# Kernel tuning notes

Measured on AMD Instinct MI355X. Metric: run time of the kernel, lower is better.

The kernel has to match this reference:

```python
"""One inference step of a bidirectional hybrid diffusion / flow-matching trunk (DEPTH layers), run for
(i) a context pass over new requests and (ii) a denoising step over noisy latent tokens, with shared weights.

Layer l (sandwich RMSNorm, adaLN shift/scale/gate from SiLU(cond) @ w_mod[l]):
  even l: one combined input projection -> [bidirectional chunked GLA heads | windowed GQA heads with sink]
          -> concatenated -> one output projection
  odd  l: multi-head latent attention (low-rank q / kv, decoupled 2-D rotary key)
  every l: squared-ReLU MLP (hidden 4*D_MODEL)
Context tokens are modulated by c_ctx and read only context tokens; latent tokens read all context tokens
(and, for GLA, start each direction's scan from that direction's final context state).

Inputs:
  x_prompt       (BATCH, SEQ, D_MODEL)
  x_sample       (DEC_BATCH, DEC_SEQ, D_MODEL)
  state_gla_fwd  (DEC_BATCH, N_AB, H_A, DK_A, DV_A)   final forward context scan state per even layer
  state_gla_bwd  (DEC_BATCH, N_AB, H_A, DK_A, DV_A)   final backward context scan state per even layer
  cache_swa_k    (DEC_BATCH, N_AB, PAST_LEN, KV_B, D_B) context keys of windowed GQA (no rotary)
  cache_swa_v    (DEC_BATCH, N_AB, PAST_LEN, KV_B, D_B) context values of windowed GQA
  cache_mla_ckv  (DEC_BATCH, N_C, PAST_LEN, KV_LORA)  normalised compressed context kv latent per odd layer
  cache_mla_kr   (DEC_BATCH, N_C, PAST_LEN, ROPE_C)   decoupled context key (no rotary) per odd layer
  c              (DEC_BATCH, D_MODEL), c_ctx (D_MODEL,), then weights.
Output tuple:
  (y_prompt (BATCH, SEQ, D_MODEL), y_sample (DEC_BATCH, DEC_SEQ, D_MODEL),
   new_state_gla_fwd (BATCH, N_AB, H_A, DK_A, DV_A), new_state_gla_bwd (BATCH, N_AB, H_A, DK_A, DV_A),
   new_cache_swa_k (BATCH, N_AB, SEQ, KV_B, D_B), new_cache_swa_v (BATCH, N_AB, SEQ, KV_B, D_B),
   new_cache_mla_ckv (BATCH, N_C, SEQ, KV_LORA), new_cache_mla_kr (BATCH, N_C, SEQ, ROPE_C))
"""
import jax
import jax.numpy as jnp
from jax import lax

D_MODEL = 1024
BATCH = 16
SEQ = 256
DEPTH = 4
DEC_BATCH = 2
DEC_SEQ = 1024
PAST_LEN = 512

GRID_W = 64
N_AB = (DEPTH + 1) // 2
N_C = DEPTH // 2
D_FF = 4 * D_MODEL
EPS = 1e-6
ROPE_BASE = 10000.0
Q_BLOCK = 128
H_A = 4
DK_A = D_MODEL // 16
DV_A = D_MODEL // 8
GK_RANK = 16
GATE_NORM = 16.0
GLA_CHUNK = 64
H_B = 8
KV_B = 2
G_B = H_B // KV_B
D_B = 64
WINDOW = 128
WIN_BLOCK = 128
AB_SPLITS = (H_A * DK_A, H_A * DK_A, H_A * DV_A, H_A * DV_A, 2 * GK_RANK, H_B * D_B, KV_B * D_B, KV_B * D_B)
AB_IN = 2 * H_A * DK_A + 2 * H_A * DV_A + 2 * GK_RANK + H_B * D_B + 2 * KV_B * D_B
MIX_AB = H_A * DV_A + H_B * D_B
H_C = 16
NOPE_C = 64
ROPE_C = 32
V_C = 64
Q_LORA = 384
KV_LORA = 256
DOWN_C = Q_LORA + KV_LORA + ROPE_C


def rmsnorm(x, g):
    xf = x.astype(jnp.float32)
    y = xf * lax.rsqrt(jnp.mean(xf * xf, axis=-1, keepdims=True) + EPS)
    return (y * g.astype(jnp.float32)).astype(x.dtype)


def split_last(x, sizes):
    out, o = [], 0
    for s in sizes:
        out.append(x[..., o:o + s])
        o += s
    return out


def rope_2d(x, rows, cols):
    hd = x.shape[-1]
    nf = hd // 4
    inv = ROPE_BASE ** (-jnp.arange(nf, dtype=jnp.float32) / nf)
    ang = jnp.stack([rows[:, None] * inv, cols[:, None] * inv], axis=1)
    ang = ang.reshape((ang.shape[0],) + (1,) * (x.ndim - 3) + (2, nf))
    cos, sin = jnp.cos(ang), jnp.sin(ang)
    xr = x.astype(jnp.float32).reshape(x.shape[:-1] + (2, 2, nf))
    x1, x2 = xr[..., 0, :], xr[..., 1, :]
    out = jnp.stack([x1 * cos - x2 * sin, x1 * sin + x2 * cos], axis=-2)
    return out.reshape(x.shape).astype(x.dtype)


def adaln(cvec, w_mod, b_mod):
    m = jax.nn.silu(cvec) @ w_mod + b_mod
    m = m.reshape(cvec.shape[0], 1, 6, D_MODEL)
    return [m[:, :, i] for i in range(6)]


def pre(x, g, shift, scale):
    return rmsnorm(x, g) * (1 + scale) + shift


def post(x, out, g, gate):
    return x + gate * rmsnorm(out, g)


def sq_relu_mlp(h, w1, w2):
    return jnp.square(jax.nn.relu(h @ w1)) @ w2


def gla_chunked(q, k, v, g, s0):
    B, L, H, _ = q.shape
    dv = v.shape[-1]
    nc = L // GLA_CHUNK

    def chunks(a):
        return a.astype(jnp.float32).reshape(B, nc, GLA_CHUNK, H, a.shape[-1]).transpose(1, 0, 3, 2, 4)

    causal = jnp.tril(jnp.ones((GLA_CHUNK, GLA_CHUNK), dtype=bool))

    def step(s, inp):
        qc, kc, vc, gc = inp
        b = jnp.cumsum(gc, axis=2)
        o_inter = jnp.einsum('bhtd,bhde->bhte', qc * jnp.exp(b), s)
        diff = b[:, :, :, None, :] - b[:, :, None, :, :]
        decay = jnp.exp(jnp.where(causal[:, :, None], diff, -jnp.inf))
        att = jnp.einsum('bhtsd,bhsd->bhts', qc[:, :, :, None, :] * decay, kc)
        o_intra = jnp.einsum('bhts,bhse->bhte', att, vc)
        b_last = b[:, :, -1:, :]
        s_new = jnp.exp(b_last[:, :, 0, :])[..., None] * s + jnp.einsum('bhsd,bhse->bhde', kc * jnp.exp(b_last - b), vc)
        return s_new, o_inter + o_intra

    s_fin, o = lax.scan(step, s0.astype(jnp.float32), (chunks(q), chunks(k), chunks(v), chunks(g)))
    o = o.transpose(1, 0, 3, 2, 4).reshape(B, L, H, dv)
    return o, s_fin


def dense_attn(q, k, v, scale, sink=None):
    B, Lq, KV, G, d = q.shape
    nb = Lq // Q_BLOCK
    qb = q.reshape(B, nb, Q_BLOCK, KV, G, d).transpose(1, 0, 2, 3, 4, 5)

    def block(qblk):
        s = jnp.einsum('bqkgd,bskd->bkgqs', qblk, k).astype(jnp.float32) * scale
        if sink is not None:
            sk = jnp.broadcast_to(sink.astype(jnp.float32).reshape(1, KV, G, 1, 1), s.shape[:-1] + (1,))
            p = jax.nn.softmax(jnp.concatenate([sk, s], axis=-1), axis=-1)[..., 1:]
        else:
            p = jax.nn.softmax(s, axis=-1)
        return jnp.einsum('bkgqs,bskd->bqkgd', p.astype(v.dtype), v)

    o = lax.map(block, qb)
    return o.transpose(1, 0, 2, 3, 4, 5).reshape(B, Lq, KV, G, v.shape[-1])


def banded_attn(q, k, v, k_ctx, v_ctx, scale, sink):
    B, L, KV, G, d = q.shape
    W = WIN_BLOCK
    nb = L // W
    Lc = k_ctx.shape[1]
    qb = q.reshape(B, nb, W, KV, G, d)

    def band(a):
        ap = jnp.pad(a, ((0, 0), (W, W), (0, 0), (0, 0))).reshape(B, nb + 2, W, KV, a.shape[-1])
        return jnp.concatenate([ap[:, :-2], ap[:, 1:-1], ap[:, 2:]], axis=2)

    kb, vb = band(k), band(v)
    qi = jnp.arange(L).reshape(nb, W)
    ki = jnp.arange(nb)[:, None] * W - W + jnp.arange(3 * W)[None, :]
    mask = (ki[:, None, :] >= 0) & (ki[:, None, :] < L) & (jnp.abs(qi[:, :, None] - ki[:, None, :]) <= WINDOW)
    s_loc = jnp.einsum('bnqkgd,bnskd->bnkgqs', qb, kb).astype(jnp.float32) * scale
    s_loc = jnp.where(mask[None, :, None, None], s_loc, -jnp.inf)
    s_ctx = jnp.einsum('bnqkgd,bckd->bnkgqc', qb, k_ctx).astype(jnp.float32) * scale
    s_sink = jnp.broadcast_to(sink.astype(jnp.float32).reshape(1, 1, KV, G, 1, 1), s_ctx.shape[:-1] + (1,))
    p = jax.nn.softmax(jnp.concatenate([s_sink, s_ctx, s_loc], axis=-1), axis=-1)
    p_ctx = p[..., 1:1 + Lc].astype(v.dtype)
    p_loc = p[..., 1 + Lc:].astype(v.dtype)
    o = jnp.einsum('bnkgqc,bckd->bnqkgd', p_ctx, v_ctx) + jnp.einsum('bnkgqs,bnskd->bnqkgd', p_loc, vb)
    return o.reshape(B, L, KV, G, v.shape[-1])


def mixer_ab(h, w_in, w_gk_f, b_gk_f, w_gk_b, b_gk_b, g_gla, sink, w_out, ctx=None, pos=None):
    B, L, _ = h.shape
    q_a, k_a, v_a, g_a, gk_lo, q_b, k_b, v_b = split_last(h @ w_in, AB_SPLITS)
    q_a = q_a.reshape(B, L, H_A, DK_A) * (DK_A ** -0.5)
    k_a = k_a.reshape(B, L, H_A, DK_A)
    v_a = v_a.reshape(B, L, H_A, DV_A)

    def log_decay(lo, w, b):
        return (jax.nn.log_sigmoid((lo @ w + b).astype(jnp.float32)) / GATE_NORM).reshape(B, L, H_A, DK_A)

    ld_f = log_decay(gk_lo[..., :GK_RANK], w_gk_f, b_gk_f)
    ld_b = log_decay(gk_lo[..., GK_RANK:], w_gk_b, b_gk_b)
    if ctx is None:
        s0_f = jnp.zeros((B, H_A, DK_A, DV_A), jnp.float32)
        s0_b = jnp.zeros((B, H_A, DK_A, DV_A), jnp.float32)
    else:
        s0_f, s0_b, k_ctx, v_ctx = ctx
    rev = lambda a: jnp.flip(a, axis=1)
    o_fwd, s_fwd = gla_chunked(q_a, k_a, v_a, ld_f, s0_f)
    o_bwd, s_bwd = gla_chunked(rev(q_a), rev(k_a), rev(v_a), rev(ld_b), s0_b)
    o_gla = (o_fwd + rev(o_bwd)).astype(h.dtype)
    o_gla = rmsnorm(o_gla, g_gla) * jax.nn.silu(g_a.reshape(B, L, H_A, DV_A))

    q_b = q_b.reshape(B, L, H_B, D_B)
    k_b = k_b.reshape(B, L, KV_B, D_B)
    v_b = v_b.reshape(B, L, KV_B, D_B)
    scale = D_B ** -0.5
    sink_g = sink.reshape(KV_B, G_B)
    if ctx is None:
        o_swa = dense_attn(q_b.reshape(B, L, KV_B, G_B, D_B), k_b, v_b, scale, sink_g)
        new = (s_fwd.astype(h.dtype), s_bwd.astype(h.dtype), k_b, v_b)
    else:
        rows, cols = pos
        q_b = rope_2d(q_b, rows, cols)
        k_b = rope_2d(k_b, rows, cols)
        o_swa = banded_attn(q_b.reshape(B, L, KV_B, G_B, D_B), k_b, v_b, k_ctx, v_ctx, scale, sink_g)
        new = None
    out = jnp.concatenate([o_gla.reshape(B, L, H_A * DV_A), o_swa.reshape(B, L, H_B * D_B)], axis=-1) @ w_out
    return out, new


def mla_expand(c_kv, k_rope, w_ukv):
    B, L, _ = c_kv.shape
    kv = (c_kv @ w_ukv).reshape(B, L, H_C, NOPE_C + V_C)
    k = jnp.concatenate([kv[..., :NOPE_C], jnp.broadcast_to(k_rope[:, :, None, :], (B, L, H_C, ROPE_C))], axis=-1)
    return k, kv[..., NOPE_C:]


def mixer_c(h, w_down, g_q, g_kv, w_uq, w_ukv, w_o, ctx=None, pos=None):
    B, L, _ = h.shape
    c_q, c_kv, k_rope = split_last(h @ w_down, (Q_LORA, KV_LORA, ROPE_C))
    q = (rmsnorm(c_q, g_q) @ w_uq).reshape(B, L, H_C, NOPE_C + ROPE_C)
    c_kv = rmsnorm(c_kv, g_kv)
    if ctx is None:
        k, v = mla_expand(c_kv, k_rope, w_ukv)
        new = (c_kv, k_rope)
    else:
        rows, cols = pos
        q = jnp.concatenate([q[..., :NOPE_C], rope_2d(q[..., NOPE_C:], rows, cols)], axis=-1)
        k, v = mla_expand(c_kv, rope_2d(k_rope, rows, cols), w_ukv)
        ckv_ctx, kr_ctx = ctx
        k_c, v_c = mla_expand(ckv_ctx, kr_ctx, w_ukv)
        k = jnp.concatenate([k_c, k], axis=1)
        v = jnp.concatenate([v_c, v], axis=1)
        new = None
    o = dense_attn(q[:, :, :, None, :], k, v, (NOPE_C + ROPE_C) ** -0.5)
    return o.reshape(B, L, H_C * V_C) @ w_o, new


def setup_inputs(seed: int = 0) -> dict:
    key = jax.random.key(seed)
    ks = jax.random.split(key, 32)

    def nrm(k, shape, scale):
        return jax.random.normal(k, shape, jnp.float32) * scale

    return {
        'x_prompt': nrm(ks[0], (BATCH, SEQ, D_MODEL), 1.0),
        'x_sample': nrm(ks[1], (DEC_BATCH, DEC_SEQ, D_MODEL), 1.0),
        'state_gla_fwd': nrm(ks[2], (DEC_BATCH, N_AB, H_A, DK_A, DV_A), 0.5),
        'state_gla_bwd': nrm(ks[3], (DEC_BATCH, N_AB, H_A, DK_A, DV_A), 0.5),
        'cache_swa_k': nrm(ks[4], (DEC_BATCH, N_AB, PAST_LEN, KV_B, D_B), 1.0),
        'cache_swa_v': nrm(ks[5], (DEC_BATCH, N_AB, PAST_LEN, KV_B, D_B), 1.0),
        'cache_mla_ckv': nrm(ks[6], (DEC_BATCH, N_C, PAST_LEN, KV_LORA), 1.0),
        'cache_mla_kr': nrm(ks[7], (DEC_BATCH, N_C, PAST_LEN, ROPE_C), 1.0),
        'c': nrm(ks[8], (DEC_BATCH, D_MODEL), 1.0),
        'c_ctx': nrm(ks[9], (D_MODEL,), 1.0),
        'w_mod': nrm(ks[10], (DEPTH, D_MODEL, 6 * D_MODEL), 0.5 * D_MODEL ** -0.5),
        'b_mod': nrm(ks[11], (DEPTH, 6 * D_MODEL), 0.02),
        'g_norm': 1.0 + nrm(ks[12], (DEPTH, 4, D_MODEL), 0.05),
        'w_ff1': nrm(ks[13], (DEPTH, D_MODEL, D_FF), D_MODEL ** -0.5),
        'w_ff2': nrm(ks[14], (DEPTH, D_FF, D_MODEL), D_FF ** -0.5),
        'w_in_ab': nrm(ks[15], (N_AB, D_MODEL, AB_IN), D_MODEL ** -0.5),
        'w_gk_f': nrm(ks[16], (N_AB, GK_RANK, H_A * DK_A), GK_RANK ** -0.5),
        'b_gk_f': nrm(ks[17], (N_AB, H_A * DK_A), 0.1),
        'w_gk_b': nrm(ks[18], (N_AB, GK_RANK, H_A * DK_A), GK_RANK ** -0.5),
        'b_gk_b': nrm(ks[19], (N_AB, H_A * DK_A), 0.1),
        'g_gla': 1.0 + nrm(ks[20], (N_AB, DV_A), 0.05),
        'swa_sink': nrm(ks[21], (N_AB, H_B), 0.5),
        'w_out_ab': nrm(ks[22], (N_AB, MIX_AB, D_MODEL), MIX_AB ** -0.5),
        'w_mla_down': nrm(ks[23], (N_C, D_MODEL, DOWN_C), D_MODEL ** -0.5),
        'g_mla_q': 1.0 + nrm(ks[24], (N_C, Q_LORA), 0.05),
        'g_mla_kv': 1.0 + nrm(ks[25], (N_C, KV_LORA), 0.05),
        'w_mla_uq': nrm(ks[26], (N_C, Q_LORA, H_C * (NOPE_C + ROPE_C)), Q_LORA ** -0.5),
        'w_mla_ukv': nrm(ks[27], (N_C, KV_LORA, H_C * (NOPE_C + V_C)), KV_LORA ** -0.5),
        'w_mla_o': nrm(ks[28], (N_C, H_C * V_C, D_MODEL), (H_C * V_C) ** -0.5),
    }


def reference(x_prompt, x_sample, state_gla_fwd, state_gla_bwd, cache_swa_k, cache_swa_v, cache_mla_ckv,
              cache_mla_kr, c, c_ctx, w_mod, b_mod, g_norm, w_ff1, w_ff2, w_in_ab, w_gk_f, b_gk_f, w_gk_b,
              b_gk_b, g_gla, swa_sink, w_out_ab, w_mla_down, g_mla_q, g_mla_kv, w_mla_uq, w_mla_ukv, w_mla_o):
    n_rows = x_sample.shape[1] // GRID_W
    rows = jnp.repeat(jnp.arange(n_rows, dtype=jnp.float32), GRID_W)
    cols = jnp.tile(jnp.arange(GRID_W, dtype=jnp.float32), n_rows)
    pos = (rows, cols)

    xp, xs = x_prompt, x_sample
    st_f, st_b, sk, sv, ckv, ckr = [], [], [], [], [], []
    for l in range(DEPTH):
        mp = adaln(c_ctx[None, :], w_mod[l], b_mod[l])
        ms = adaln(c, w_mod[l], b_mod[l])
        g = g_norm[l]
        hp = pre(xp, g[0], mp[0], mp[1])
        hs = pre(xs, g[0], ms[0], ms[1])
        i = l // 2
        if l % 2 == 0:
            wts = (w_in_ab[i], w_gk_f[i], b_gk_f[i], w_gk_b[i], b_gk_b[i], g_gla[i], swa_sink[i], w_out_ab[i])
            op, (s_f, s_b, k_c, v_c) = mixer_ab(hp, *wts)
            os_, _ = mixer_ab(hs, *wts, ctx=(state_gla_fwd[:, i], state_gla_bwd[:, i], cache_swa_k[:, i], cache_swa_v[:, i]), pos=pos)
            st_f.append(s_f)
            st_b.append(s_b)
            sk.append(k_c)
            sv.append(v_c)
        else:
            wts = (w_mla_down[i], g_mla_q[i], g_mla_kv[i], w_mla_uq[i], w_mla_ukv[i], w_mla_o[i])
            op, (c_kv, k_r) = mixer_c(hp, *wts)
            os_, _ = mixer_c(hs, *wts, ctx=(cache_mla_ckv[:, i], cache_mla_kr[:, i]), pos=pos)
            ckv.append(c_kv)
            ckr.append(k_r)
        xp = post(xp, op, g[1], mp[2])
        xs = post(xs, os_, g[1], ms[2])
        xp = post(xp, sq_relu_mlp(pre(xp, g[2], mp[3], mp[4]), w_ff1[l], w_ff2[l]), g[3], mp[5])
        xs = post(xs, sq_relu_mlp(pre(xs, g[2], ms[3], ms[4]), w_ff1[l], w_ff2[l]), g[3], ms[5])

    new_state_gla_fwd = jnp.stack(st_f, axis=1)
    new_state_gla_bwd = jnp.stack(st_b, axis=1)
    new_cache_swa_k = jnp.stack(sk, axis=1)
    new_cache_swa_v = jnp.stack(sv, axis=1)
    new_cache_mla_ckv = jnp.stack(ckv, axis=1)
    new_cache_mla_kr = jnp.stack(ckr, axis=1)
    return (xp, xs, new_state_gla_fwd, new_state_gla_bwd, new_cache_swa_k, new_cache_swa_v, new_cache_mla_ckv, new_cache_mla_kr)
```

## Files before the change

kernel.hip:

```cpp
#include <hip/hip_runtime.h>
#include <hip/hip_cooperative_groups.h>
#include <cstdio>
#include <cstdint>
namespace cg = cooperative_groups;

#ifndef MK_ONE_LAUNCH
#define MK_ONE_LAUNCH 1
#endif

#define LAS __attribute__((address_space(3)))
typedef unsigned short bf16_t;
typedef short bf16x8 __attribute__((ext_vector_type(8)));
typedef float f32x4 __attribute__((ext_vector_type(4)));
typedef float f32x2 __attribute__((ext_vector_type(2)));
typedef unsigned u32x4 __attribute__((ext_vector_type(4)));
typedef unsigned u32x2 __attribute__((ext_vector_type(2)));

constexpr int D = 1024, TP = 4096, TS = 2048, T = TP + TS, FF = 4096;
constexpr int NPROJ = 2336, NPROJ_PAD = 2560, NDOWN = 672, NDOWN_PAD = 768;
constexpr int C_QA = 0, C_KA = 256, C_VA = 512, C_GA = 1024, C_LO = 1536, C_QB = 1568, C_KB = 2080, C_VB = 2208;
constexpr float EPS = 1e-6f;
constexpr int NTHREADS = 512, NWAVES = 8;
constexpr int LDS_BYTES = 147456;

constexpr size_t O_X = 0, O_SF = 6291456, O_SB = 7340032, O_CK = 8388608, O_CV = 9437184, O_CKV = 10485760, O_CKR = 12582912;

constexpr size_t MiB = 1u << 20;
constexpr size_t WS_WFF1 = 0, WS_WFF2 = 32 * MiB, WS_WIN = 64 * MiB, WS_WOUT = 74 * MiB, WS_WDOWN = 78 * MiB, WS_WUQ = 81 * MiB,
                 WS_WUKV = 84 * MiB, WS_WO = 86 * MiB, WS_MOD = 90 * MiB, WS_TAB = 91 * MiB, WS_CSK = 92 * MiB, WS_CSV = 93 * MiB,
                 WS_H = 94 * MiB, WS_MIX = 106 * MiB, WS_OUT = 118 * MiB, WS_U = 166 * MiB, WS_PROJ = 214 * MiB, WS_CTL = 250 * MiB;
constexpr size_t CTL_BYTES = 16384;
constexpr size_t WS_LOC = WS_U, WS_DEC = WS_U + 24 * MiB;
constexpr size_t WS_Q = WS_U, WS_KVX = WS_U + 18 * MiB;
constexpr size_t WS_DOWN = WS_PROJ, WS_CQ = WS_PROJ + 18 * MiB, WS_CKV = WS_PROJ + 23 * MiB, WS_KR = WS_PROJ + 27 * MiB;
constexpr size_t OUT_SPLIT = (size_t)T * D;
constexpr size_t DOWN_SPLIT = (WS_DOWN - WS_OUT) / 4;

__device__ __forceinline__ unsigned f2bf(float f) { unsigned u = __builtin_bit_cast(unsigned, f); return (u + 0x7fffu + ((u >> 16) & 1u)) >> 16; }
__device__ __forceinline__ unsigned pk2(float lo, float hi) { return f2bf(lo) | (f2bf(hi) << 16); }
__device__ __forceinline__ float bf2f(unsigned short b) { return __builtin_bit_cast(float, (unsigned)b << 16); }
__device__ __forceinline__ float bflo(unsigned w) { return __builtin_bit_cast(float, w << 16); }
__device__ __forceinline__ float bfhi(unsigned w) { return __builtin_bit_cast(float, w & 0xffff0000u); }
__device__ __forceinline__ void unpack8(const u32x4 v, float* f) {
    f[0] = bflo(v.x); f[1] = bfhi(v.x); f[2] = bflo(v.y); f[3] = bfhi(v.y); f[4] = bflo(v.z); f[5] = bfhi(v.z); f[6] = bflo(v.w); f[7] = bfhi(v.w);
}
__device__ __forceinline__ u32x4 pack8(const float* f) { u32x4 o; o.x = pk2(f[0], f[1]); o.y = pk2(f[2], f[3]); o.z = pk2(f[4], f[5]); o.w = pk2(f[6], f[7]); return o; }
__device__ __forceinline__ float wave_sum(float v) {
#pragma unroll
    for (int o = 1; o < 64; o <<= 1) v += __shfl_xor(v, o);
    return v;
}
__device__ __forceinline__ float silu_f(float x) { return x / (1.f + __expf(-x)); }

namespace pg8 {
constexpr int BM = 256, BK = 64, HALF = 128, HTB = HALF * BK * 2, NXCD = 8, WGM = 8;
__host__ __device__ __forceinline__ int lds_byte(int r, int c) { const int st = (r >> 4) * 2 + (c >> 5), rr = r & 15, cc = c & 31, ob = rr * 64 + cc * 2; return st * 1024 + (ob ^ (((ob >> 9) & 1) << 5)); }
__host__ __device__ __forceinline__ void stage_rc(int b, int& R, int& C) { const int st = b / 1024, sb = b % 1024, swz = sb ^ (((sb >> 9) & 1) << 5); R = (st >> 1) * 16 + swz / 64; C = (st & 1) * 32 + (swz % 64) / 2; }
__host__ __device__ __forceinline__ int perm32(int rho) { const int n = rho >> 4, i = rho & 15; return 8 * (i >> 2) + 4 * n + (i & 3); }

struct Unit { int pm, pn; };
struct Gemm { const bf16_t* A; const bf16_t* Bt; int M, N, K, lda, ldb, npn, a_split; };

struct StaticOrder {
    int nM, nN, nwg, G, c;
    __device__ void init(int M, int N, int G_, int c_) { nM = M / BM; nN = N / BM; nwg = nM * nN; G = G_; c = c_; }
    __device__ bool next(int i, Unit& u) const {
        const long L = (long)i * G + c; if (L >= nwg) return false;
        int wgid = (int)L; { const int q = nwg / NXCD, r = nwg % NXCD, xcd = wgid % NXCD, off = wgid / NXCD; wgid = (xcd < r ? xcd * (q + 1) : r * (q + 1) + (xcd - r) * q) + off; }
        const int nig = WGM * nN, gid = wgid / nig, fm = gid * WGM, gsz = (nM - fm) < WGM ? (nM - fm) : WGM;
        u.pm = fm + ((wgid % nig) % gsz); u.pn = (wgid % nig) / gsz; return true;
    }
};

__device__ __forceinline__ unsigned cvt_pk_bf16(float lo, float hi) { unsigned r; asm volatile("v_cvt_pk_bf16_f32 %0, %1, %2" : "=v"(r) : "v"(lo), "v"(hi)); return r; }

template <int ACT  > struct EpiBf16 {
    static constexpr bool PERM = true;
    bf16_t* O; int ldc;
    __device__ __forceinline__ void operator()(const f32x4 (&acc)[2][2][4][2], const Unit& u, int wr, int wc, int fr, int fq) const {
        const int row0 = u.pm * BM + wr * 64 + fr, col0 = u.pn * BM + wc * 32 + 8 * fq;
#pragma unroll
        for (int ai = 0; ai < 2; ++ai)
#pragma unroll
            for (int m = 0; m < 4; ++m) { __builtin_amdgcn_sched_barrier(0); bf16_t* rowp = O + (size_t)(row0 + ai * HALF + m * 16) * ldc + col0;
#pragma unroll
                for (int bj = 0; bj < 2; ++bj) { f32x4 v0 = acc[ai][bj][m][0], v1 = acc[ai][bj][m][1];
                    if (ACT == 1) {
#pragma unroll
                        for (int j = 0; j < 4; ++j) { float a = fmaxf(v0[j], 0.f), b = fmaxf(v1[j], 0.f); v0[j] = a * a; v1[j] = b * b; } }
                    u32x4 w; w.x = cvt_pk_bf16(v0[0], v0[1]); w.y = cvt_pk_bf16(v0[2], v0[3]); w.z = cvt_pk_bf16(v1[0], v1[1]); w.w = cvt_pk_bf16(v1[2], v1[3]);
                    *(u32x4*)(rowp + bj * HALF) = w; } }
    }
};
struct EpiProj {
    static constexpr bool PERM = true;
    bf16_t* O; float* outp; int li;
    __device__ __forceinline__ void operator()(const f32x4 (&acc)[2][2][4][2], const Unit& u, int wr, int wc, int fr, int fq) const {
        const int row0 = u.pm * BM + wr * 64 + fr, col0 = u.pn * BM + wc * 32 + 8 * fq;
#pragma unroll
        for (int ai = 0; ai < 2; ++ai)
#pragma unroll
            for (int m = 0; m < 4; ++m) { __builtin_amdgcn_sched_barrier(0); const int row = row0 + ai * HALF + m * 16; bf16_t* rowp = O + (size_t)row * NPROJ_PAD + col0;
#pragma unroll
                for (int bj = 0; bj < 2; ++bj) { const f32x4 v0 = acc[ai][bj][m][0], v1 = acc[ai][bj][m][1];
                    u32x4 w; w.x = cvt_pk_bf16(v0[0], v0[1]); w.y = cvt_pk_bf16(v0[2], v0[3]); w.z = cvt_pk_bf16(v1[0], v1[1]); w.w = cvt_pk_bf16(v1[2], v1[3]);
                    *(u32x4*)(rowp + bj * HALF) = w;
                    const int col = col0 + bj * HALF;
                    if (row < TP && col >= C_KB && col < NPROJ) {
                        const int b = row >> 8, t = row & 255;
                        float* dst = outp + ((col < C_VB) ? (O_CK - C_KB) : (O_CV - C_VB)) + ((size_t)((b * 2 + li) * 256 + t)) * 128 + col;
                        *(f32x4*)dst = v0; *(f32x4*)(dst + 4) = v1; } } }
    }
};
struct EpiF32 {
    static constexpr bool PERM = true;
    float* O; int ldc; int npn; size_t split_stride;
    __device__ __forceinline__ void operator()(const f32x4 (&acc)[2][2][4][2], const Unit& u, int wr, int wc, int fr, int fq) const {
        const int s = u.pn / npn, pn = u.pn - s * npn;
        float* base = O + (size_t)s * split_stride;
        const int row0 = u.pm * BM + wr * 64 + fr, col0 = pn * BM + wc * 32 + 8 * fq;
#pragma unroll
        for (int ai = 0; ai < 2; ++ai)
#pragma unroll
            for (int m = 0; m < 4; ++m) { __builtin_amdgcn_sched_barrier(0); float* rowp = base + (size_t)(row0 + ai * HALF + m * 16) * ldc + col0;
#pragma unroll
                for (int bj = 0; bj < 2; ++bj) { *(f32x4*)(rowp + bj * HALF) = acc[ai][bj][m][0]; *(f32x4*)(rowp + bj * HALF + 4) = acc[ai][bj][m][1]; } }
    }
};

template <class Epi, class Sched>
__device__ __forceinline__ void gemm_phase(LAS unsigned char* lds, const Gemm g, const Sched& S, const Epi& E, const int tid) {
    const int wid = __builtin_amdgcn_readfirstlane(tid >> 6), lane = tid & 63, wr = wid >> 2, wc = wid & 3, fr = lane & 15, fq = lane >> 4;
    const int K = g.K, nt = K / BK;
    unsigned voffA[2], voffB[2];
#pragma unroll
    for (int i = 0; i < 2; ++i) { int R, C; stage_rc(tid * 16 + i * 8192, R, C); const int Rb = Epi::PERM ? ((R & ~31) + perm32(R & 31)) : R;
        voffA[i] = (unsigned)(R * g.lda + C) * 2u; voffB[i] = (unsigned)(Rb * g.ldb + C) * 2u; }
    const size_t kstep = (size_t)(BK * 2);
    const size_t hstepA = (size_t)HALF * g.lda * 2, hstepB = (size_t)HALF * g.ldb * 2;
    const size_t tstepA = 2 * hstepA, tstepB = 2 * hstepB;
    const unsigned ldsw = (unsigned)wid * 1024u;
    const int aoff = lds_byte(wr * 64 + fr, fq * 8), boff = lds_byte(wc * 32 + fr, fq * 8);
#define PG8_SA(b, h) (((b) * 2 + (h)) * HTB)
#define PG8_SB(b, h) ((4 + (b) * 2 + (h)) * HTB)
#define PG8_STAGE(bufoff, gbase, voff) do { _Pragma("unroll") for (int _i = 0; _i < 2; ++_i) \
        __builtin_amdgcn_global_load_lds((const unsigned*)((const char*)(gbase) + (voff)[_i]), (LAS unsigned*)(lds + (bufoff) + ldsw + _i * 8192), 16, 0, 0); } while (0)
#define PG8_LDA(dst, b, h) do { _Pragma("unroll") for (int m = 0; m < 4; ++m) _Pragma("unroll") for (int k = 0; k < 2; ++k) dst[m][k] = *(const LAS bf16x8*)(lds + PG8_SA(b, h) + aoff + m * 2048 + k * 1024); } while (0)
#define PG8_LDB(dst, b, h) do { _Pragma("unroll") for (int n = 0; n < 2; ++n) _Pragma("unroll") for (int k = 0; k < 2; ++k) dst[n][k] = *(const LAS bf16x8*)(lds + PG8_SB(b, h) + boff + n * 2048 + k * 1024); } while (0)
#define PG8_MMA(ai, bj, At, Bt) do { __builtin_amdgcn_s_setprio(1); _Pragma("unroll") for (int m = 0; m < 4; ++m) _Pragma("unroll") for (int n = 0; n < 2; ++n) _Pragma("unroll") for (int k = 0; k < 2; ++k) \
        acc[ai][bj][m][n] = __builtin_amdgcn_mfma_f32_16x16x32_bf16(Bt[n][k], At[m][k], acc[ai][bj][m][n], 0, 0, 0); __builtin_amdgcn_s_setprio(0); } while (0)
#define PG8_WAIT_V(n) asm volatile("s_waitcnt vmcnt(" #n ")" ::: "memory")
#define PG8_WAIT_L(n) asm volatile("s_waitcnt lgkmcnt(" #n ")" ::: "memory")
#define PG8_BAR __builtin_amdgcn_s_barrier()
#define PG8_SCHED __builtin_amdgcn_sched_barrier(0)
#define PG8_UA(u) ((const char*)g.A + (size_t)(u).pm * tstepA + (size_t)((u).pn / g.npn) * (size_t)g.a_split * 2)
#define PG8_UB(u) ((const char*)g.Bt + (size_t)(u).pn * tstepB)
    Unit cur, nxt; int ui = 0;
    if (!S.next(0, cur)) return;
    f32x4 acc[2][2][4][2];
#pragma unroll
    for (int a = 0; a < 2; ++a)
#pragma unroll
        for (int b = 0; b < 2; ++b)
#pragma unroll
            for (int m = 0; m < 4; ++m)
#pragma unroll
                for (int n = 0; n < 2; ++n) acc[a][b][m][n] = (f32x4){0.f, 0.f, 0.f, 0.f};
    bf16x8 At[4][2], B0[2][2], B1[2][2];
    const char* cA = PG8_UA(cur); const char* cB = PG8_UB(cur);
    PG8_STAGE(PG8_SB(0, 0), cB, voffB); PG8_STAGE(PG8_SB(0, 1), cB + hstepB, voffB); PG8_STAGE(PG8_SA(0, 0), cA, voffA); PG8_STAGE(PG8_SA(0, 1), cA + hstepA, voffA);
    if (wr == 1) PG8_BAR;
    PG8_WAIT_V(2); PG8_BAR;
    PG8_STAGE(PG8_SB(1, 0), cB + kstep, voffB); PG8_STAGE(PG8_SA(1, 0), cA + kstep, voffA); PG8_STAGE(PG8_SB(1, 1), cB + hstepB + kstep, voffB);
    PG8_WAIT_V(6); PG8_BAR;
    for (;;) {
        const bool has_next = S.next(ui + 1, nxt);
        const char* nA = has_next ? PG8_UA(nxt) : cA; const char* nB = has_next ? PG8_UB(nxt) : cB;
        for (int t = 0; t < nt; t += 2) {
            const bool last = (t == nt - 2);
            const char* a1 = cA + (size_t)(t + 1) * kstep;
            const char* a2 = last ? nA : cA + (size_t)(t + 2) * kstep; const char* b2 = last ? nB : cB + (size_t)(t + 2) * kstep;
            const char* a3 = a2 + kstep; const char* b3 = b2 + kstep;
            PG8_LDB(B0, 0, 0); PG8_LDB(B1, 0, 1); PG8_SCHED; PG8_LDA(At, 0, 0); PG8_STAGE(PG8_SA(1, 1), a1 + hstepA, voffA);
            PG8_WAIT_V(8); PG8_WAIT_L(0); PG8_BAR; PG8_MMA(0, 0, At, B0); PG8_MMA(0, 1, At, B1); PG8_BAR; PG8_SCHED;
            PG8_LDA(At, 0, 1); PG8_STAGE(PG8_SB(0, 0), b2, voffB); PG8_STAGE(PG8_SB(0, 1), b2 + hstepB, voffB); PG8_STAGE(PG8_SA(0, 0), a2, voffA);
            PG8_WAIT_V(8); PG8_WAIT_L(0); PG8_BAR; PG8_MMA(1, 0, At, B0); PG8_MMA(1, 1, At, B1); PG8_BAR; PG8_SCHED;
            PG8_LDB(B0, 1, 0); PG8_LDB(B1, 1, 1); PG8_SCHED; PG8_LDA(At, 1, 0); PG8_STAGE(PG8_SA(0, 1), a2 + hstepA, voffA);
            PG8_WAIT_V(8); PG8_WAIT_L(0); PG8_BAR; PG8_MMA(0, 0, At, B0); PG8_MMA(0, 1, At, B1); PG8_BAR; PG8_SCHED;
            PG8_LDA(At, 1, 1); PG8_STAGE(PG8_SB(1, 0), b3, voffB); PG8_STAGE(PG8_SB(1, 1), b3 + hstepB, voffB); PG8_STAGE(PG8_SA(1, 0), a3, voffA);
            PG8_WAIT_V(8); PG8_WAIT_L(0); PG8_BAR; PG8_MMA(1, 0, At, B0); PG8_MMA(1, 1, At, B1); PG8_BAR; PG8_SCHED;
        }
        if (wr == 0) PG8_BAR;
        E(acc, cur, wr, wc, fr, fq);
        if (!has_next) break;
#pragma unroll
        for (int a = 0; a < 2; ++a)
#pragma unroll
            for (int b = 0; b < 2; ++b)
#pragma unroll
                for (int m = 0; m < 4; ++m)
#pragma unroll
                    for (int n = 0; n < 2; ++n) acc[a][b][m][n] = (f32x4){0.f, 0.f, 0.f, 0.f};
        cur = nxt; cA = nA; cB = nB; ++ui;
        if (wr == 1) PG8_BAR;
    }
    PG8_WAIT_V(0);
    PG8_BAR;
#undef PG8_SA
#undef PG8_SB
#undef PG8_STAGE
#undef PG8_LDA
#undef PG8_LDB
#undef PG8_MMA
#undef PG8_WAIT_V
#undef PG8_WAIT_L
#undef PG8_BAR
#undef PG8_SCHED
#undef PG8_UA
#undef PG8_UB
}
}

struct Args { const float* in[29]; float* out; unsigned char* ws; int ph_lo, ph_hi; };
struct Ctx { unsigned char* ws; float* out; int z, tid, bid, G; };

#define MFMA16(a, b, c) __builtin_amdgcn_mfma_f32_16x16x32_bf16((a), (b), (c), 0, 0, 0)

__device__ __forceinline__ void transpose_item(const float* W, int K, int N, bf16_t* WT, int npad, int ksub, LAS float* scr, int item, int lane) {
    const int nblk = N / 32, kb = item / nblk, nb = item % nblk, k0 = 64 * kb, n0 = 32 * nb;
#pragma unroll 8
    for (int i = 0; i < 32; ++i) { const int kk = 2 * i + (lane >> 5); scr[kk * 33 + (lane & 31)] = W[(size_t)(k0 + kk) * N + n0 + (lane & 31)]; }
    asm volatile("s_waitcnt lgkmcnt(0)" ::: "memory");
    const int c = lane & 7;
    const int ks = k0 / ksub, kin = k0 - ks * ksub;
    bf16_t* dbase = WT + (size_t)ks * npad * ksub + kin + 8 * c;
#pragma unroll
    for (int j = 0; j < 4; ++j) { const int n = (lane >> 3) + 8 * j; const LAS float* s = scr + (8 * c) * 33 + n;
        u32x4 o; o.x = pk2(s[0 * 33], s[1 * 33]); o.y = pk2(s[2 * 33], s[3 * 33]); o.z = pk2(s[4 * 33], s[5 * 33]); o.w = pk2(s[6 * 33], s[7 * 33]);
        *(u32x4*)(dbase + (size_t)(n0 + n) * ksub) = o; }
    asm volatile("s_waitcnt lgkmcnt(0)" ::: "memory");
}

struct MatDesc { const float* W; bf16_t* WT; int K, N, npad, ksub, items; };
__device__ __forceinline__ MatDesc get_mat(const Args& a, const Ctx& cx, int mi) {
    MatDesc m; unsigned char* ws = cx.ws;
    if (mi < 4)       { m.W = a.in[13 + cx.z] + (size_t)mi * D * FF; m.WT = (bf16_t*)(ws + WS_WFF1) + (size_t)mi * FF * D; m.K = D; m.N = FF; m.npad = FF; m.ksub = D; }
    else if (mi < 8)  { const int l = mi - 4; m.W = a.in[14 + cx.z] + (size_t)l * FF * D; m.WT = (bf16_t*)(ws + WS_WFF2) + (size_t)l * FF * D; m.K = FF; m.N = D; m.npad = D; m.ksub = FF / 2; }
    else if (mi < 10) { const int i = mi - 8; m.W = a.in[15 + cx.z] + (size_t)i * D * NPROJ; m.WT = (bf16_t*)(ws + WS_WIN) + (size_t)i * NPROJ_PAD * D; m.K = D; m.N = NPROJ; m.npad = NPROJ_PAD; m.ksub = D; }
    else if (mi < 12) { const int i = mi - 10; m.W = a.in[22 + cx.z] + (size_t)i * D * D; m.WT = (bf16_t*)(ws + WS_WOUT) + (size_t)i * D * D; m.K = D; m.N = D; m.npad = D; m.ksub = D / 2; }
    else if (mi < 14) { const int i = mi - 12; m.W = a.in[23 + cx.z] + (size_t)i * D * NDOWN; m.WT = (bf16_t*)(ws + WS_WDOWN) + (size_t)i * NDOWN_PAD * D; m.K = D; m.N = NDOWN; m.npad = NDOWN_PAD; m.ksub = D / 2; }
    else if (mi < 16) { const int i = mi - 14; m.W = a.in[26 + cx.z] + (size_t)i * 384 * 1536; m.WT = (bf16_t*)(ws + WS_WUQ) + (size_t)i * 1536 * 384; m.K = 384; m.N = 1536; m.npad = 1536; m.ksub = 384; }
    else if (mi < 18) { const int i = mi - 16; m.W = a.in[27 + cx.z] + (size_t)i * 256 * 2048; m.WT = (bf16_t*)(ws + WS_WUKV) + (size_t)i * 2048 * 256; m.K = 256; m.N = 2048; m.npad = 2048; m.ksub = 256; }
    else              { const int i = mi - 18; m.W = a.in[28 + cx.z] + (size_t)i * D * D; m.WT = (bf16_t*)(ws + WS_WO) + (size_t)i * D * D; m.K = D; m.N = D; m.npad = D; m.ksub = D / 2; }
    m.items = (m.K / 64) * (m.N / 32);
    return m;
}

__device__ __forceinline__ void prologue(const Args& a, const Ctx& cx, LAS unsigned char* lds) {
    const int tid = cx.tid, lane = tid & 63, wave = tid >> 6, G = cx.G, bid = cx.bid;
    unsigned char* ws = cx.ws;
    {
        LAS float* sc = (LAS float*)lds;
        LAS float* red = (LAS float*)(lds + 12288);
        for (int i = tid; i < 3 * D; i += NTHREADS) { const int g = i >> 10, k = i & 1023; const float v = (g == 0) ? a.in[9 + cx.z][k] : a.in[8 + cx.z][(g - 1) * D + k]; sc[i] = silu_f(v); }
        __syncthreads();
        float* MOD = (float*)(ws + WS_MOD);
        for (int it = bid; it < 4 * 48; it += G) {
            const int l = it / 48, jb = it % 48, jq = tid & 31, kg = tid >> 5, j = jb * 128 + jq * 4;
            const float* wp = a.in[10 + cx.z] + ((size_t)l * D + kg * 64) * 6144 + j;
            f32x4 a0 = {0.f, 0.f, 0.f, 0.f}, a1 = a0, a2 = a0;
#pragma unroll 8
            for (int k = 0; k < 64; ++k) { const f32x4 w = *(const f32x4*)(wp + (size_t)k * 6144); const int kk = kg * 64 + k;
                a0 += w * sc[kk]; a1 += w * sc[D + kk]; a2 += w * sc[2 * D + kk]; }
#pragma unroll
            for (int e = 0; e < 4; ++e) { red[(kg * 3 + 0) * 128 + jq * 4 + e] = a0[e]; red[(kg * 3 + 1) * 128 + jq * 4 + e] = a1[e]; red[(kg * 3 + 2) * 128 + jq * 4 + e] = a2[e]; }
            __syncthreads();
            if (tid < 384) { const int g = tid >> 7, jj = tid & 127; float s = 0.f;
#pragma unroll
                for (int q = 0; q < 16; ++q) s += red[(q * 3 + g) * 128 + jj];
                MOD[((size_t)l * 3 + g) * 6144 + jb * 128 + jj] = s + a.in[11 + cx.z][(size_t)l * 6144 + jb * 128 + jj]; }
            __syncthreads();
        }
    }
    __syncthreads();
    {
        LAS float* scr = (LAS float*)(lds + wave * 16384);
        const int gw = bid * NWAVES + wave, NGW = G * NWAVES;
        int base = 0;
        for (int mi = 0; mi < 20; ++mi) {
            const MatDesc m = get_mat(a, cx, mi);
            int first = (gw - base) % NGW; if (first < 0) first += NGW;
            for (int it = first; it < m.items; it += NGW) transpose_item(m.W, m.K, m.N, m.WT, m.npad, m.ksub, scr, it, lane);
            base += m.items;
        }
    }
    {
        const size_t gt = (size_t)bid * NTHREADS + tid, NGT = (size_t)G * NTHREADS;
        for (int i = 0; i < 2; ++i) {
            u32x4* z1 = (u32x4*)((bf16_t*)(ws + WS_WIN) + (size_t)i * NPROJ_PAD * D + (size_t)NPROJ * D);
            for (size_t x = gt; x < (size_t)(NPROJ_PAD - NPROJ) * D / 8; x += NGT) z1[x] = (u32x4){0u, 0u, 0u, 0u};
            for (int ks = 0; ks < 2; ++ks) {
                u32x4* z2 = (u32x4*)((bf16_t*)(ws + WS_WDOWN) + (size_t)i * NDOWN_PAD * D + (size_t)ks * NDOWN_PAD * (D / 2) + (size_t)NDOWN * (D / 2));
                for (size_t x = gt; x < (size_t)(NDOWN_PAD - NDOWN) * (D / 2) / 8; x += NGT) z2[x] = (u32x4){0u, 0u, 0u, 0u}; }
        }
        f32x2* tab64 = (f32x2*)(ws + WS_TAB); f32x2* tab32 = tab64 + 64 * 16;
        for (size_t x = gt; x < 64 * 16; x += NGT) { const int pos = (int)x >> 4, f = (int)x & 15; const float inv = powf(10000.f, -(float)f / 16.f); const float ang = (float)pos * inv; tab64[x] = (f32x2){cosf(ang), sinf(ang)}; }
        for (size_t x = gt; x < 64 * 8; x += NGT) { const int pos = (int)x >> 3, f = (int)x & 7; const float inv = powf(10000.f, -(float)f / 8.f); const float ang = (float)pos * inv; tab32[x] = (f32x2){cosf(ang), sinf(ang)}; }
        bf16_t* csk = (bf16_t*)(ws + WS_CSK); bf16_t* csv = (bf16_t*)(ws + WS_CSV);
        for (size_t x = gt; x < (size_t)2 * 2 * 512 * 128 / 4; x += NGT) {
            const size_t e = x * 4; const int b = (int)(e / (2 * 65536)), i = (int)(e / 65536) & 1; const size_t r = e % 65536;
            const size_t d = ((size_t)(i * 2 + b)) * 65536 + r;
            const f32x4 k = *(const f32x4*)(a.in[4 + cx.z] + e), v = *(const f32x4*)(a.in[5 + cx.z] + e);
            *(u32x2*)(csk + d) = (u32x2){pk2(k[0], k[1]), pk2(k[2], k[3])};
            *(u32x2*)(csv + d) = (u32x2){pk2(v[0], v[1]), pk2(v[2], v[3])};
        }
    }
}

__device__ __forceinline__ int mod_group(int r) { return r < TP ? 0 : 1 + ((r - TP) >> 10); }

__device__ __forceinline__ void pre_rows(const Args& a, const Ctx& cx, int l) {
    const int lane = cx.tid & 63, gw = cx.bid * NWAVES + (cx.tid >> 6), NGW = cx.G * NWAVES;
    const float* MOD = (const float*)(cx.ws + WS_MOD) + (size_t)l * 3 * 6144;
    const float* gA = a.in[12 + cx.z] + (size_t)l * 4 * D;
    bf16_t* H = (bf16_t*)(cx.ws + WS_H);
    for (int r = gw; r < T; r += NGW) {
        const float* xr = (r < TP) ? a.in[0 + cx.z] + (size_t)r * D : a.in[1 + cx.z] + (size_t)(r - TP) * D;
        const float* m = MOD + (size_t)mod_group(r) * 6144;
        f32x4 v[4]; float s = 0.f;
#pragma unroll
        for (int j = 0; j < 4; ++j) { v[j] = *(const f32x4*)(xr + lane * 4 + 256 * j); s += v[j][0] * v[j][0] + v[j][1] * v[j][1] + v[j][2] * v[j][2] + v[j][3] * v[j][3]; }
        const float rstd = rsqrtf(wave_sum(s) * (1.f / D) + EPS);
#pragma unroll
        for (int j = 0; j < 4; ++j) { const int c = lane * 4 + 256 * j;
            const f32x4 g = *(const f32x4*)(gA + c), sh = *(const f32x4*)(m + c), scl = *(const f32x4*)(m + D + c);
            const f32x4 h = v[j] * rstd * g * (scl + 1.f) + sh;
            *(u32x2*)(H + (size_t)r * D + c) = (u32x2){pk2(h[0], h[1]), pk2(h[2], h[3])}; }
    }
}

__device__ __forceinline__ void post_rows(const Args& a, const Ctx& cx, bool x_from_input, const float* gate_base  , const float* gB,
                                          bool has_next, const float* gC, const float* shift_base, const float* scale_base) {
    const int lane = cx.tid & 63, gw = cx.bid * NWAVES + (cx.tid >> 6), NGW = cx.G * NWAVES;
    const float* OUT = (const float*)(cx.ws + WS_OUT);
    bf16_t* H = (bf16_t*)(cx.ws + WS_H);
    for (int r = gw; r < T; r += NGW) {
        const float* xr = x_from_input ? ((r < TP) ? a.in[0 + cx.z] + (size_t)r * D : a.in[1 + cx.z] + (size_t)(r - TP) * D) : cx.out + (size_t)r * D;
        const size_t mg = (size_t)mod_group(r) * 6144;
        f32x4 o[4], x[4]; float s = 0.f;
#pragma unroll
        for (int j = 0; j < 4; ++j) { const int c = lane * 4 + 256 * j;
            o[j] = *(const f32x4*)(OUT + (size_t)r * D + c) + *(const f32x4*)(OUT + OUT_SPLIT + (size_t)r * D + c);
            x[j] = *(const f32x4*)(xr + c);
            s += o[j][0] * o[j][0] + o[j][1] * o[j][1] + o[j][2] * o[j][2] + o[j][3] * o[j][3]; }
        const float rstd = rsqrtf(wave_sum(s) * (1.f / D) + EPS);
        float s2 = 0.f;
#pragma unroll
        for (int j = 0; j < 4; ++j) { const int c = lane * 4 + 256 * j;
            const f32x4 g = *(const f32x4*)(gB + c), gt = *(const f32x4*)(gate_base + mg + c);
            x[j] = x[j] + gt * (o[j] * rstd * g);
            *(f32x4*)(cx.out + (size_t)r * D + c) = x[j];
            s2 += x[j][0] * x[j][0] + x[j][1] * x[j][1] + x[j][2] * x[j][2] + x[j][3] * x[j][3]; }
        if (has_next) {
            const float rstd2 = rsqrtf(wave_sum(s2) * (1.f / D) + EPS);
#pragma unroll
            for (int j = 0; j < 4; ++j) { const int c = lane * 4 + 256 * j;
                const f32x4 g = *(const f32x4*)(gC + c), sh = *(const f32x4*)(shift_base + mg + c), scl = *(const f32x4*)(scale_base + mg + c);
                const f32x4 h = x[j] * rstd2 * g * (scl + 1.f) + sh;
                *(u32x2*)(H + (size_t)r * D + c) = (u32x2){pk2(h[0], h[1]), pk2(h[2], h[3])}; }
        }
    }
}

__device__ __forceinline__ void mla_mid(const Args& a, const Ctx& cx, int i) {
    const int lane = cx.tid & 63, gw = cx.bid * NWAVES + (cx.tid >> 6), NGW = cx.G * NWAVES;
    const float* DOWN = (const float*)(cx.ws + WS_OUT);
    bf16_t* CQ = (bf16_t*)(cx.ws + WS_CQ); bf16_t* CKV = (bf16_t*)(cx.ws + WS_CKV); bf16_t* KR = (bf16_t*)(cx.ws + WS_KR);
    const float* gq = a.in[24 + cx.z] + (size_t)i * 384; const float* gkv = a.in[25 + cx.z] + (size_t)i * 256;
    const f32x2* tab32 = (const f32x2*)(cx.ws + WS_TAB) + 64 * 16;
    for (int r = gw; r < T + 1024; r += NGW) {
        if (r < T) {
            const float* dr = DOWN + (size_t)r * NDOWN_PAD;
            float q[6]; float s = 0.f;
#pragma unroll
            for (int j = 0; j < 6; ++j) { q[j] = dr[lane + 64 * j] + dr[DOWN_SPLIT + lane + 64 * j]; s += q[j] * q[j]; }
            const float rq = rsqrtf(wave_sum(s) * (1.f / 384.f) + EPS);
#pragma unroll
            for (int j = 0; j < 6; ++j) CQ[(size_t)r * 384 + lane + 64 * j] = (bf16_t)f2bf(q[j] * rq * gq[lane + 64 * j]);
            float kv[4]; s = 0.f;
#pragma unroll
            for (int j = 0; j < 4; ++j) { kv[j] = dr[384 + lane + 64 * j] + dr[DOWN_SPLIT + 384 + lane + 64 * j]; s += kv[j] * kv[j]; }
            const float rk = rsqrtf(wave_sum(s) * (1.f / 256.f) + EPS);
#pragma unroll
            for (int j = 0; j < 4; ++j) { const float v = kv[j] * rk * gkv[lane + 64 * j]; CKV[(size_t)r * 256 + lane + 64 * j] = (bf16_t)f2bf(v);
                if (r < TP) { const int b = r >> 8, t = r & 255; cx.out[O_CKV + ((size_t)((b * 2 + i) * 256 + t)) * 256 + lane + 64 * j] = v; } }
            if (lane < 32) {
                const float kr = dr[640 + lane] + dr[DOWN_SPLIT + 640 + lane];
                if (r < TP) { const int b = r >> 8, t = r & 255; cx.out[O_CKR + ((size_t)((b * 2 + i) * 256 + t)) * 32 + lane] = kr; KR[(size_t)r * 32 + lane] = (bf16_t)f2bf(kr); }
                else {
                    const int t = (r - TP) & 1023, half = lane >> 4, p = (lane >> 3) & 1, f = lane & 7, pos = half ? (t & 63) : (t >> 6);
                    const float other = dr[640 + (lane ^ 8)] + dr[DOWN_SPLIT + 640 + (lane ^ 8)];
                    const f32x2 cs = tab32[pos * 8 + f];
                    const float v = p ? (other * cs[1] + kr * cs[0]) : (kr * cs[0] - other * cs[1]);
                    KR[(size_t)r * 32 + lane] = (bf16_t)f2bf(v);
                }
            }
        } else {
            const int rr = r - T, b = rr >> 9, j = rr & 511;
            const float* src = a.in[6 + cx.z] + ((size_t)((b * 2 + i) * 512 + j)) * 256;
#pragma unroll
            for (int q = 0; q < 4; ++q) CKV[(size_t)r * 256 + lane + 64 * q] = (bf16_t)f2bf(src[lane + 64 * q]);
            if (lane < 32) KR[(size_t)r * 32 + lane] = (bf16_t)f2bf(a.in[7 + cx.z][((size_t)((b * 2 + i) * 512 + j)) * 32 + lane]);
        }
    }
}

struct KSeg { const bf16_t* K; int kstride; const bf16_t* K2; int k2stride; const bf16_t* V; int vstride; int k_lo, k_hi; int rope; int mask; };
struct AttnArgs { const bf16_t* Q; int qstride; int qpos0; int qrope  ; int nseg; KSeg seg0, seg1;
                  float m0, l0, scale; bf16_t* O; int ostride; const f32x2* tab64; const f32x2* tab32; };

__device__ __forceinline__ u32x4 rope8(const u32x4 own, const u32x4 partner, int p, const f32x2* tab) {
    float a[8], b[8], o[8]; unpack8(own, a); unpack8(partner, b);
#pragma unroll
    for (int e = 0; e < 8; ++e) { const f32x2 cs = tab[e]; o[e] = p ? (b[e] * cs[1] + a[e] * cs[0]) : (a[e] * cs[0] - b[e] * cs[1]); }
    return pack8(o);
}

template <int DQK>
__device__ __forceinline__ void attn_unit(LAS unsigned char* lds, const AttnArgs& A, const int tid) {
    constexpr int QS = DQK + 8, NCH = DQK / 8, NKS = DQK / 32, KCH = 64 * NCH, KPT = (KCH + NTHREADS - 1) / NTHREADS;
    LAS bf16_t* Qs = (LAS bf16_t*)lds;
    LAS bf16_t* Ks = Qs + 128 * QS;
    LAS bf16_t* VT = Ks + 2 * 64 * QS;
    const int lane = tid & 63, w = tid >> 6, fr = lane & 15, fq = lane >> 4;
    const int n0 = (A.seg0.k_hi - A.seg0.k_lo) >> 6, n1 = (A.nseg > 1) ? ((A.seg1.k_hi - A.seg1.k_lo) >> 6) : 0, ntiles = n0 + n1;
    int kkey[KPT], kch[KPT];
#pragma unroll
    for (int i = 0; i < KPT; ++i) { const int c = tid + i * NTHREADS; kkey[i] = c / NCH; kch[i] = c % NCH; }
    const int vkey = tid & 63, vch = tid >> 6;
    u32x4 kr[KPT], kp[KPT], vr; int pf_kt = 0, pf_rope = 0, pf_mask = 0;
#define ATT_PREFETCH(j) do { const bool s0_ = (j) < n0; const KSeg S = s0_ ? A.seg0 : A.seg1; const int kt = s0_ ? (A.seg0.k_lo + 64 * (j)) : (A.seg1.k_lo + 64 * ((j) - n0)); \
        _Pragma("unroll") for (int i = 0; i < KPT; ++i) if (tid + i * NTHREADS < KCH) { const int d0 = kch[i] * 8; \
            if (DQK == 96 && kch[i] >= 8) kr[i] = *(const u32x4*)(S.K2 + (size_t)(kt + kkey[i]) * S.k2stride + (d0 - 64)); \
            else { const bf16_t* src = S.K + (size_t)(kt + kkey[i]) * S.kstride; kr[i] = *(const u32x4*)(src + d0); if (DQK == 64 && S.rope) kp[i] = *(const u32x4*)(src + (d0 ^ 16)); } } \
        vr = *(const u32x4*)(S.V + (size_t)(kt + vkey) * S.vstride + vch * 8); pf_kt = kt; pf_rope = S.rope; pf_mask = S.mask; } while (0)
#define ATT_WRITE(buf) do { LAS bf16_t* Kb = Ks + (buf) * 64 * QS; LAS bf16_t* Vb = VT + (buf) * 64 * 72; \
        _Pragma("unroll") for (int i = 0; i < KPT; ++i) if (tid + i * NTHREADS < KCH) { u32x4 v = kr[i]; \
            if (DQK == 64 && pf_rope) { const int t = pf_kt + kkey[i], ch = kch[i], half = ch >> 2, p = (ch >> 1) & 1, f0 = (ch & 1) * 8, pos = half ? (t & 63) : (t >> 6); v = rope8(v, kp[i], p, A.tab64 + pos * 16 + f0); } \
            *(LAS u32x4*)(Kb + kkey[i] * QS + kch[i] * 8) = v; } \
        { LAS bf16_t* dst = Vb + (vch * 8) * 72 + vkey; const u32x4 v = vr; \
          dst[0 * 72] = (bf16_t)(v.x & 0xffff); dst[1 * 72] = (bf16_t)(v.x >> 16); dst[2 * 72] = (bf16_t)(v.y & 0xffff); dst[3 * 72] = (bf16_t)(v.y >> 16); \
          dst[4 * 72] = (bf16_t)(v.z & 0xffff); dst[5 * 72] = (bf16_t)(v.z >> 16); dst[6 * 72] = (bf16_t)(v.w & 0xffff); dst[7 * 72] = (bf16_t)(v.w >> 16); } } while (0)
    ATT_PREFETCH(0);
    __syncthreads();
    for (int c = tid; c < 128 * NCH; c += NTHREADS) {
        const int qi = c / NCH, ch = c % NCH, d0 = ch * 8;
        const bf16_t* src = A.Q + (size_t)qi * A.qstride;
        u32x4 v = *(const u32x4*)(src + d0);
        const int t = A.qpos0 + qi;
        if (A.qrope == 1) { const int half = ch >> 2, p = (ch >> 1) & 1, f0 = (ch & 1) * 8, pos = half ? (t & 63) : (t >> 6);
            const u32x4 pv = *(const u32x4*)(src + (d0 ^ 16)); v = rope8(v, pv, p, A.tab64 + pos * 16 + f0); }
        else if (A.qrope == 2 && ch >= 8) { const int c2 = ch - 8, half = c2 >> 1, p = c2 & 1, pos = half ? (t & 63) : (t >> 6);
            const u32x4 pv = *(const u32x4*)(src + 64 + ((c2 ^ 1) * 8)); v = rope8(v, pv, p, A.tab32 + pos * 8); }
        *(LAS u32x4*)(Qs + qi * QS + d0) = v;
    }
    ATT_WRITE(0);
    int cur_kt = pf_kt, cur_mask = pf_mask;
    if (ntiles > 1) ATT_PREFETCH(1);
    __syncthreads();
    bf16x8 Qf[NKS];
#pragma unroll
    for (int ks = 0; ks < NKS; ++ks) Qf[ks] = *(const LAS bf16x8*)(Qs + (w * 16 + fr) * QS + ks * 32 + fq * 8);
    float m = A.m0, l = A.l0;
    f32x4 Oa[4];
#pragma unroll
    for (int dt = 0; dt < 4; ++dt) Oa[dt] = (f32x4){0.f, 0.f, 0.f, 0.f};
    const int qp = A.qpos0 + w * 16 + fr;
    for (int j = 0; j < ntiles; ++j) {
        const LAS bf16_t* Kb = Ks + (j & 1) * 64 * QS; const LAS bf16_t* Vb = VT + (j & 1) * 64 * 72;
        f32x4 st[4];
#pragma unroll
        for (int nt = 0; nt < 4; ++nt) { st[nt] = (f32x4){0.f, 0.f, 0.f, 0.f};
#pragma unroll
            for (int ks = 0; ks < NKS; ++ks) { const bf16x8 kf = *(const LAS bf16x8*)(Kb + (nt * 16 + fr) * QS + ks * 32 + fq * 8); st[nt] = MFMA16(kf, Qf[ks], st[nt]); } }
        float mx = -1e30f;
#pragma unroll
        for (int nt = 0; nt < 4; ++nt)
#pragma unroll
            for (int jj = 0; jj < 4; ++jj) { float sc = st[nt][jj] * A.scale;
                if (cur_mask) { const int kpos = cur_kt + nt * 16 + fq * 4 + jj; const int dd = qp - kpos; if (dd > 128 || dd < -128) sc = -1e30f; }
                st[nt][jj] = sc; mx = fmaxf(mx, sc); }
        mx = fmaxf(mx, __shfl_xor(mx, 16)); mx = fmaxf(mx, __shfl_xor(mx, 32));
        const float mn = fmaxf(m, mx), alpha = __expf(m - mn);
        float rs = 0.f;
#pragma unroll
        for (int nt = 0; nt < 4; ++nt)
#pragma unroll
            for (int jj = 0; jj < 4; ++jj) { const float pe = __expf(st[nt][jj] - mn); st[nt][jj] = pe; rs += pe; }
        rs += __shfl_xor(rs, 16); rs += __shfl_xor(rs, 32);
        l = l * alpha + rs; m = mn;
#pragma unroll
        for (int dt = 0; dt < 4; ++dt) Oa[dt] = Oa[dt] * alpha;
#pragma unroll
        for (int kk = 0; kk < 2; ++kk) {
            u32x4 pb; pb.x = pk2(st[2 * kk][0], st[2 * kk][1]); pb.y = pk2(st[2 * kk][2], st[2 * kk][3]); pb.z = pk2(st[2 * kk + 1][0], st[2 * kk + 1][1]); pb.w = pk2(st[2 * kk + 1][2], st[2 * kk + 1][3]);
            const bf16x8 pf = __builtin_bit_cast(bf16x8, pb);
#pragma unroll
            for (int dt = 0; dt < 4; ++dt) {
                const LAS bf16_t* vp = Vb + (dt * 16 + fr) * 72 + 32 * kk + fq * 4;
                const u32x2 v0 = *(const LAS u32x2*)vp, v1 = *(const LAS u32x2*)(vp + 16);
                const u32x4 vv = {v0.x, v0.y, v1.x, v1.y};
                Oa[dt] = MFMA16(__builtin_bit_cast(bf16x8, vv), pf, Oa[dt]);
            }
        }
        if (j + 1 < ntiles) { ATT_WRITE((j + 1) & 1); cur_kt = pf_kt; cur_mask = pf_mask; if (j + 2 < ntiles) ATT_PREFETCH(j + 2); }
        __syncthreads();
    }
#undef ATT_PREFETCH
#undef ATT_WRITE
    const float inv = 1.f / l;
    bf16_t* op = A.O + (size_t)(w * 16 + fr) * A.ostride + fq * 4;
#pragma unroll
    for (int dt = 0; dt < 4; ++dt) *(u32x2*)(op + dt * 16) = (u32x2){pk2(Oa[dt][0] * inv, Oa[dt][1] * inv), pk2(Oa[dt][2] * inv, Oa[dt][3] * inv)};
}

__device__ __forceinline__ void swa_unit(const Args& a, const Ctx& cx, LAS unsigned char* lds, int i, int u) {
    const bf16_t* PROJ = (const bf16_t*)(cx.ws + WS_PROJ); bf16_t* MIX = (bf16_t*)(cx.ws + WS_MIX);
    AttnArgs A;
    A.tab64 = (const f32x2*)(cx.ws + WS_TAB); A.tab32 = A.tab64 + 64 * 16;
    A.qstride = NPROJ_PAD; A.ostride = D; A.scale = 0.125f; A.l0 = 1.f;
    if (u < 128) {
        const int b = u >> 6, hq = (u >> 3) & 7, qt = u & 7, kv = hq >> 2, row0 = TP + b * 1024, q0 = qt * 128;
        A.Q = PROJ + (size_t)(row0 + q0) * NPROJ_PAD + C_QB + hq * 64; A.qpos0 = q0; A.qrope = 1; A.nseg = 2;
        A.m0 = a.in[21 + cx.z][i * 8 + hq];
        const bf16_t* csk = (const bf16_t*)(cx.ws + WS_CSK) + ((size_t)(i * 2 + b)) * 65536 + kv * 64;
        const bf16_t* csv = (const bf16_t*)(cx.ws + WS_CSV) + ((size_t)(i * 2 + b)) * 65536 + kv * 64;
        A.seg0 = KSeg{csk, 128, nullptr, 0, csv, 128, 0, 512, 0, 0};
        const int lo = q0 - 128 < 0 ? 0 : q0 - 128, hi = q0 + 256 > 1024 ? 1024 : q0 + 256;
        A.seg1 = KSeg{PROJ + (size_t)row0 * NPROJ_PAD + C_KB + kv * 64, NPROJ_PAD, nullptr, 0, PROJ + (size_t)row0 * NPROJ_PAD + C_VB + kv * 64, NPROJ_PAD, lo, hi, 1, 1};
        A.O = MIX + (size_t)(row0 + q0) * D + 512 + hq * 64;
    } else {
        const int v = u - 128, b = v >> 4, hq = (v >> 1) & 7, qt = v & 1, kv = hq >> 2, row0 = b * 256, q0 = qt * 128;
        A.Q = PROJ + (size_t)(row0 + q0) * NPROJ_PAD + C_QB + hq * 64; A.qpos0 = q0; A.qrope = 0; A.nseg = 1;
        A.m0 = a.in[21 + cx.z][i * 8 + hq];
        A.seg0 = KSeg{PROJ + (size_t)row0 * NPROJ_PAD + C_KB + kv * 64, NPROJ_PAD, nullptr, 0, PROJ + (size_t)row0 * NPROJ_PAD + C_VB + kv * 64, NPROJ_PAD, 0, 256, 0, 0};
        A.seg1 = A.seg0;
        A.O = MIX + (size_t)(row0 + q0) * D + 512 + hq * 64;
    }
    attn_unit<64>(lds, A, cx.tid);
}

__device__ __forceinline__ void mla_unit(const Args& a, const Ctx& cx, LAS unsigned char* lds, int u) {
    const bf16_t* Q = (const bf16_t*)(cx.ws + WS_Q); const bf16_t* KVX = (const bf16_t*)(cx.ws + WS_KVX); const bf16_t* KR = (const bf16_t*)(cx.ws + WS_KR);
    bf16_t* MIX = (bf16_t*)(cx.ws + WS_MIX);
    AttnArgs A;
    A.tab64 = (const f32x2*)(cx.ws + WS_TAB); A.tab32 = A.tab64 + 64 * 16;
    A.qstride = 1536; A.ostride = D; A.scale = 0.10206207261596577f; A.l0 = 0.f; A.m0 = -1e30f;
    if (u < 256) {
        const int b = u >> 7, h = (u >> 3) & 15, qt = u & 7, row0 = TP + b * 1024, q0 = qt * 128, crow0 = T + b * 512;
        A.Q = Q + (size_t)(row0 + q0) * 1536 + h * 96; A.qpos0 = q0; A.qrope = 2; A.nseg = 2;
        A.seg0 = KSeg{KVX + (size_t)crow0 * 2048 + h * 128, 2048, KR + (size_t)crow0 * 32, 32, KVX + (size_t)crow0 * 2048 + h * 128 + 64, 2048, 0, 512, 0, 0};
        A.seg1 = KSeg{KVX + (size_t)row0 * 2048 + h * 128, 2048, KR + (size_t)row0 * 32, 32, KVX + (size_t)row0 * 2048 + h * 128 + 64, 2048, 0, 1024, 0, 0};
        A.O = MIX + (size_t)(row0 + q0) * D + h * 64;
    } else {
        const int v = u - 256, b = v >> 5, h = (v >> 1) & 15, qt = v & 1, row0 = b * 256, q0 = qt * 128;
        A.Q = Q + (size_t)(row0 + q0) * 1536 + h * 96; A.qpos0 = q0; A.qrope = 0; A.nseg = 1;
        A.seg0 = KSeg{KVX + (size_t)row0 * 2048 + h * 128, 2048, KR + (size_t)row0 * 32, 32, KVX + (size_t)row0 * 2048 + h * 128 + 64, 2048, 0, 256, 0, 0};
        A.seg1 = A.seg0;
        A.O = MIX + (size_t)(row0 + q0) * D + h * 64;
    }
    attn_unit<96>(lds, A, cx.tid);
}

constexpr int GL_G = 0;
constexpr int GL_STF = 32768, GL_STB = 51200;
constexpr int GL_LO = 32768, GL_WF = 40960, GL_WB = 45056, GL_BF = 49152, GL_BB = 49408;
constexpr int GL_QF = 69632, GL_KF = 78848, GL_QB = 88064, GL_KB = 97280;
constexpr int GL_VT = 106496;
constexpr int GL_AF = 124928, GL_AB = 134144;

__device__ __forceinline__ void gla_gates(const Args& a, const Ctx& cx, LAS unsigned char* lds, int i, int tok0, int h) {
    const int tid = cx.tid;
    const bf16_t* PROJ = (const bf16_t*)(cx.ws + WS_PROJ);
    LAS float* LO = (LAS float*)(lds + GL_LO); LAS float* WF = (LAS float*)(lds + GL_WF); LAS float* WB = (LAS float*)(lds + GL_WB);
    LAS float* BF = (LAS float*)(lds + GL_BF); LAS float* BB = (LAS float*)(lds + GL_BB);
    LAS float* Gf = (LAS float*)(lds + GL_G); LAS float* Gb = Gf + 4096;
    { const int t = tid >> 3, j0 = (tid & 7) * 4; const u32x2 v = *(const u32x2*)(PROJ + (size_t)(tok0 + t) * NPROJ_PAD + C_LO + j0);
      LO[t * 32 + j0] = bflo(v.x); LO[t * 32 + j0 + 1] = bfhi(v.x); LO[t * 32 + j0 + 2] = bflo(v.y); LO[t * 32 + j0 + 3] = bfhi(v.y); }
    for (int x = tid; x < 1024; x += NTHREADS) { const int r = x >> 6, d = x & 63;
        WF[x] = a.in[16 + cx.z][((size_t)i * 16 + r) * 256 + h * 64 + d]; WB[x] = a.in[18 + cx.z][((size_t)i * 16 + r) * 256 + h * 64 + d]; }
    if (tid < 64) { BF[tid] = a.in[17 + cx.z][i * 256 + h * 64 + tid]; BB[tid] = a.in[19 + cx.z][i * 256 + h * 64 + tid]; }
    __syncthreads();
    { const int d = tid & 63, tg = tid >> 6;
      LAS float* SEG = (LAS float*)(lds + GL_LO + 8192 + 8192 + 1024);
      float wf[16], wb[16];
#pragma unroll
      for (int r = 0; r < 16; ++r) { wf[r] = WF[r * 64 + d]; wb[r] = WB[r * 64 + d]; }
      const float bfv = BF[d], bbv = BB[d];
      float gf[8], gb[8];
#pragma unroll
      for (int tt = 0; tt < 8; ++tt) { const int t = tg * 8 + tt; float xf = bfv, xb = bbv;
#pragma unroll
          for (int r = 0; r < 16; ++r) { xf += LO[t * 32 + r] * wf[r]; xb += LO[t * 32 + 16 + r] * wb[r]; }
          gf[tt] = (fminf(xf, 0.f) - log1pf(__expf(-fabsf(xf)))) * (1.f / 16.f); gb[tt] = (fminf(xb, 0.f) - log1pf(__expf(-fabsf(xb)))) * (1.f / 16.f); }
#pragma unroll
      for (int tt = 1; tt < 8; ++tt) gf[tt] += gf[tt - 1];
#pragma unroll
      for (int tt = 6; tt >= 0; --tt) gb[tt] += gb[tt + 1];
      SEG[tg * 64 + d] = gf[7]; SEG[512 + tg * 64 + d] = gb[0];
      __syncthreads();
      float offf = 0.f, offb = 0.f;
#pragma unroll
      for (int q = 0; q < 8; ++q) { const float a_ = SEG[q * 64 + d], b_ = SEG[512 + q * 64 + d]; offf += (q < tg) ? a_ : 0.f; offb += (q > tg) ? b_ : 0.f; }
#pragma unroll
      for (int tt = 0; tt < 8; ++tt) { const int t = tg * 8 + tt; Gf[t * 64 + d] = gf[tt] + offf; Gb[t * 64 + d] = gb[tt] + offb; } }
    __syncthreads();
}

__device__ __forceinline__ void gla_load_vt(const bf16_t* PROJ, LAS unsigned char* lds, int tok0, int h, const int tid) {
    const int s = tid & 63, e0 = (tid >> 6) * 16;
    LAS bf16_t* VT = (LAS bf16_t*)(lds + GL_VT);
    const bf16_t* src = PROJ + (size_t)(tok0 + s) * NPROJ_PAD + C_VA + h * 128 + e0;
#pragma unroll
    for (int q = 0; q < 2; ++q) { const u32x4 v = *(const u32x4*)(src + q * 8); LAS bf16_t* dst = VT + (e0 + q * 8) * 72 + s;
        dst[0 * 72] = (bf16_t)(v.x & 0xffff); dst[1 * 72] = (bf16_t)(v.x >> 16); dst[2 * 72] = (bf16_t)(v.y & 0xffff); dst[3 * 72] = (bf16_t)(v.y >> 16);
        dst[4 * 72] = (bf16_t)(v.z & 0xffff); dst[5 * 72] = (bf16_t)(v.z >> 16); dst[6 * 72] = (bf16_t)(v.w & 0xffff); dst[7 * 72] = (bf16_t)(v.w >> 16); }
}

__device__ __forceinline__ void gla_local_unit(const Args& a, const Ctx& cx, LAS unsigned char* lds, int i, int u) {
    const int cg_ = u >> 2, h = u & 3, tok0 = cg_ * 64, tid = cx.tid, lane = tid & 63, w = tid >> 6, fr = lane & 15, fq = lane >> 4;
    const bf16_t* PROJ = (const bf16_t*)(cx.ws + WS_PROJ);
    float* LOC = (float*)(cx.ws + WS_LOC); float* DEC = (float*)(cx.ws + WS_DEC);
    __syncthreads();
    gla_gates(a, cx, lds, i, tok0, h);
    LAS float* Gf = (LAS float*)(lds + GL_G); LAS float* Gb = Gf + 4096;
    LAS bf16_t* KTf = (LAS bf16_t*)(lds + GL_KF); LAS bf16_t* KTb = (LAS bf16_t*)(lds + GL_KB);
    LAS bf16_t* VT = (LAS bf16_t*)(lds + GL_VT);
    { const int s = tid >> 3, d0 = (tid & 7) * 8; const u32x4 kv = *(const u32x4*)(PROJ + (size_t)(tok0 + s) * NPROJ_PAD + C_KA + h * 64 + d0);
      float k[8]; unpack8(kv, k);
#pragma unroll
      for (int e = 0; e < 8; ++e) { const int d = d0 + e;
          KTf[d * 72 + s] = (bf16_t)f2bf(k[e] * __expf(Gf[63 * 64 + d] - Gf[s * 64 + d]));
          KTb[d * 72 + s] = (bf16_t)f2bf(k[e] * __expf(Gb[d] - Gb[s * 64 + d])); } }
    gla_load_vt(PROJ, lds, tok0, h, tid);
    if (tid < 128) { const int dir = tid >> 6, d = tid & 63; DEC[((size_t)(dir * 96 + cg_) * 4 + h) * 64 + d] = __expf(dir ? Gb[d] : Gf[63 * 64 + d]); }
    __syncthreads();
    const int dir = w >> 2, dtile = w & 3;
    const LAS bf16_t* KT = dir ? KTb : KTf;
    bf16x8 af[2];
#pragma unroll
    for (int ks = 0; ks < 2; ++ks) af[ks] = *(const LAS bf16x8*)(KT + (dtile * 16 + fr) * 72 + ks * 32 + fq * 8);
    float* dst = LOC + ((size_t)(dir * 96 + cg_) * 4 + h) * 8192;
#pragma unroll
    for (int et = 0; et < 8; ++et) { f32x4 acc = {0.f, 0.f, 0.f, 0.f};
#pragma unroll
        for (int ks = 0; ks < 2; ++ks) { const bf16x8 bfv = *(const LAS bf16x8*)(VT + (et * 16 + fr) * 72 + ks * 32 + fq * 8); acc = MFMA16(af[ks], bfv, acc); }
#pragma unroll
        for (int j = 0; j < 4; ++j) dst[(dtile * 16 + fq * 4 + j) * 128 + et * 16 + fr] = acc[j]; }
}

__device__ __forceinline__ void gla_out_unit(const Args& a, const Ctx& cx, LAS unsigned char* lds, int i, int u) {
    const int cg_ = u >> 2, h = u & 3, tok0 = cg_ * 64, tid = cx.tid, lane = tid & 63, w = tid >> 6, fr = lane & 15, fq = lane >> 4;
    const bf16_t* PROJ = (const bf16_t*)(cx.ws + WS_PROJ); bf16_t* MIX = (bf16_t*)(cx.ws + WS_MIX);
    const float* LOC = (const float*)(cx.ws + WS_LOC); const float* DEC = (const float*)(cx.ws + WS_DEC);
    __syncthreads();
    gla_gates(a, cx, lds, i, tok0, h);
    LAS float* Gf = (LAS float*)(lds + GL_G); LAS float* Gb = Gf + 4096;
    const bool samp = cg_ >= 64;
    const int b = samp ? (cg_ - 64) >> 4 : cg_ >> 2, c = samp ? (cg_ - 64) & 15 : cg_ & 3, nc = samp ? 16 : 4, cbase = cg_ - c;
    {
        const int d = tid >> 3, e0 = (tid & 7) * 16;
        f32x4 Sf[4], Sb[4];
        if (samp) { const float* s0f = a.in[2 + cx.z] + ((size_t)((b * 2 + i) * 4 + h)) * 8192 + d * 128 + e0; const float* s0b = a.in[3 + cx.z] + ((size_t)((b * 2 + i) * 4 + h)) * 8192 + d * 128 + e0;
#pragma unroll
            for (int q = 0; q < 4; ++q) { Sf[q] = *(const f32x4*)(s0f + q * 4); Sb[q] = *(const f32x4*)(s0b + q * 4); } }
        else {
#pragma unroll
            for (int q = 0; q < 4; ++q) { Sf[q] = (f32x4){0.f, 0.f, 0.f, 0.f}; Sb[q] = Sf[q]; } }
        for (int j = 0; j < c; ++j) { const size_t ix = (size_t)(0 * 96 + cbase + j) * 4 + h; const float dec = DEC[ix * 64 + d]; const float* lp = LOC + ix * 8192 + d * 128 + e0;
#pragma unroll
            for (int q = 0; q < 4; ++q) Sf[q] = Sf[q] * dec + *(const f32x4*)(lp + q * 4); }
        for (int j = nc - 1; j > c; --j) { const size_t ix = (size_t)(1 * 96 + cbase + j) * 4 + h; const float dec = DEC[ix * 64 + d]; const float* lp = LOC + ix * 8192 + d * 128 + e0;
#pragma unroll
            for (int q = 0; q < 4; ++q) Sb[q] = Sb[q] * dec + *(const f32x4*)(lp + q * 4); }
        if (!samp) {
            if (c == nc - 1) { const size_t ix = (size_t)(0 * 96 + cg_) * 4 + h; const float dec = DEC[ix * 64 + d]; const float* lp = LOC + ix * 8192 + d * 128 + e0;
                float* o = cx.out + O_SF + ((size_t)((b * 2 + i) * 4 + h)) * 8192 + d * 128 + e0;
#pragma unroll
                for (int q = 0; q < 4; ++q) *(f32x4*)(o + q * 4) = Sf[q] * dec + *(const f32x4*)(lp + q * 4); }
            if (c == 0) { const size_t ix = (size_t)(1 * 96 + cg_) * 4 + h; const float dec = DEC[ix * 64 + d]; const float* lp = LOC + ix * 8192 + d * 128 + e0;
                float* o = cx.out + O_SB + ((size_t)((b * 2 + i) * 4 + h)) * 8192 + d * 128 + e0;
#pragma unroll
                for (int q = 0; q < 4; ++q) *(f32x4*)(o + q * 4) = Sb[q] * dec + *(const f32x4*)(lp + q * 4); }
        }
        LAS bf16_t* STf = (LAS bf16_t*)(lds + GL_STF); LAS bf16_t* STb = (LAS bf16_t*)(lds + GL_STB);
#pragma unroll
        for (int q = 0; q < 4; ++q)
#pragma unroll
            for (int e = 0; e < 4; ++e) { STf[(e0 + q * 4 + e) * 72 + d] = (bf16_t)f2bf(Sf[q][e]); STb[(e0 + q * 4 + e) * 72 + d] = (bf16_t)f2bf(Sb[q][e]); }
    }
    {
        const int t = tid >> 3, d0 = (tid & 7) * 8;
        const u32x4 qv = *(const u32x4*)(PROJ + (size_t)(tok0 + t) * NPROJ_PAD + C_QA + h * 64 + d0);
        const u32x4 kv = *(const u32x4*)(PROJ + (size_t)(tok0 + t) * NPROJ_PAD + C_KA + h * 64 + d0);
        float q[8], k[8], o1[8], o2[8], o3[8], o4[8]; unpack8(qv, q); unpack8(kv, k);
#pragma unroll
        for (int e = 0; e < 8; ++e) { const float gf = Gf[t * 64 + d0 + e], gb = Gb[t * 64 + d0 + e];
            o1[e] = q[e] * 0.125f * __expf(gf); o2[e] = k[e] * __expf(-gf); o3[e] = q[e] * 0.125f * __expf(gb); o4[e] = k[e] * __expf(-gb); }
        *(LAS u32x4*)((LAS bf16_t*)(lds + GL_QF) + t * 72 + d0) = pack8(o1);
        *(LAS u32x4*)((LAS bf16_t*)(lds + GL_KF) + t * 72 + d0) = pack8(o2);
        *(LAS u32x4*)((LAS bf16_t*)(lds + GL_QB) + t * 72 + d0) = pack8(o3);
        *(LAS u32x4*)((LAS bf16_t*)(lds + GL_KB) + t * 72 + d0) = pack8(o4);
    }
    gla_load_vt(PROJ, lds, tok0, h, tid);
    __syncthreads();
    {
        const int dir = w >> 2, tt = w & 3;
        const LAS bf16_t* Qm = (const LAS bf16_t*)(lds + (dir ? GL_QB : GL_QF)); const LAS bf16_t* Km = (const LAS bf16_t*)(lds + (dir ? GL_KB : GL_KF));
        LAS bf16_t* AT = (LAS bf16_t*)(lds + (dir ? GL_AB : GL_AF));
        bf16x8 af[2];
#pragma unroll
        for (int ks = 0; ks < 2; ++ks) af[ks] = *(const LAS bf16x8*)(Qm + (tt * 16 + fr) * 72 + ks * 32 + fq * 8);
#pragma unroll
        for (int st = 0; st < 4; ++st) { f32x4 acc = {0.f, 0.f, 0.f, 0.f};
#pragma unroll
            for (int ks = 0; ks < 2; ++ks) { const bf16x8 bfv = *(const LAS bf16x8*)(Km + (st * 16 + fr) * 72 + ks * 32 + fq * 8); acc = MFMA16(af[ks], bfv, acc); }
#pragma unroll
            for (int j = 0; j < 4; ++j) { const int t = tt * 16 + fq * 4 + j, s = st * 16 + fr; const bool keep = dir ? (s >= t) : (s <= t);
                AT[t * 72 + s] = (bf16_t)f2bf(keep ? acc[j] : 0.f); } }
    }
    __syncthreads();
    {
        const int tt = w & 3, eg = w >> 2;
        LAS float* OS = (LAS float*)(lds + GL_G);
        const LAS bf16_t* VT = (const LAS bf16_t*)(lds + GL_VT);
        bf16x8 a1[2], a2[2], a3[2], a4[2];
#pragma unroll
        for (int ks = 0; ks < 2; ++ks) { const int off = (tt * 16 + fr) * 72 + ks * 32 + fq * 8;
            a1[ks] = *(const LAS bf16x8*)((const LAS bf16_t*)(lds + GL_QF) + off); a2[ks] = *(const LAS bf16x8*)((const LAS bf16_t*)(lds + GL_AF) + off);
            a3[ks] = *(const LAS bf16x8*)((const LAS bf16_t*)(lds + GL_QB) + off); a4[ks] = *(const LAS bf16x8*)((const LAS bf16_t*)(lds + GL_AB) + off); }
        f32x4 accs[4];
#pragma unroll
        for (int q = 0; q < 4; ++q) { const int et = eg * 4 + q; f32x4 acc = {0.f, 0.f, 0.f, 0.f};
#pragma unroll
            for (int ks = 0; ks < 2; ++ks) { const int off = (et * 16 + fr) * 72 + ks * 32 + fq * 8;
                const bf16x8 b1 = *(const LAS bf16x8*)((const LAS bf16_t*)(lds + GL_STF) + off), b2 = *(const LAS bf16x8*)(VT + off), b3 = *(const LAS bf16x8*)((const LAS bf16_t*)(lds + GL_STB) + off);
                acc = MFMA16(a1[ks], b1, acc); acc = MFMA16(a2[ks], b2, acc); acc = MFMA16(a3[ks], b3, acc); acc = MFMA16(a4[ks], b2, acc); }
            accs[q] = acc; }
#pragma unroll
        for (int q = 0; q < 4; ++q)
#pragma unroll
            for (int j = 0; j < 4; ++j) OS[(tt * 16 + fq * 4 + j) * 128 + (eg * 4 + q) * 16 + fr] = accs[q][j];
    }
    __syncthreads();
    {
        const int t = tid >> 3, e0 = (tid & 7) * 16;
        const LAS float* OS = (const LAS float*)(lds + GL_G);
        float o[16]; float ss = 0.f;
#pragma unroll
        for (int e = 0; e < 16; ++e) { o[e] = OS[t * 128 + e0 + e]; ss += o[e] * o[e]; }
        ss += __shfl_xor(ss, 1); ss += __shfl_xor(ss, 2); ss += __shfl_xor(ss, 4);
        const float rstd = rsqrtf(ss * (1.f / 128.f) + EPS);
        const bf16_t* gp = PROJ + (size_t)(tok0 + t) * NPROJ_PAD + C_GA + h * 128 + e0;
        const float* gg = a.in[20 + cx.z] + i * 128 + e0;
        float gt[16]; unpack8(*(const u32x4*)gp, gt); unpack8(*(const u32x4*)(gp + 8), gt + 8);
#pragma unroll
        for (int e = 0; e < 16; ++e) o[e] = o[e] * rstd * gg[e] * silu_f(gt[e]);
        bf16_t* op = MIX + (size_t)(tok0 + t) * D + h * 128 + e0;
        *(u32x4*)op = pack8(o); *(u32x4*)(op + 8) = pack8(o + 8);
    }
}


#define XB_TMO      128
#define XB_XCNT(j)  (256  + 64 * (j))
#define XB_XSUB(j)  (1280 + 64 * (j))
#define XB_XGEN(j)  (2304 + 64 * (j))
#define XB_TOP      3328
#define XB_TOPGEN   3392
#define XCD_BAR_WORDS 3456
#define XB_SPIN_CAP (1u << 18)
__device__ __forceinline__ unsigned xb_ld(unsigned* p)              { return __hip_atomic_load(p, __ATOMIC_RELAXED, __HIP_MEMORY_SCOPE_AGENT); }
__device__ __forceinline__ unsigned xb_add(unsigned* p, unsigned v) { return __hip_atomic_fetch_add(p, v, __ATOMIC_RELAXED, __HIP_MEMORY_SCOPE_AGENT); }
__device__ __forceinline__ unsigned xb_xcc_id() { return (unsigned)__builtin_amdgcn_s_getreg((3 << 11) | 20) & 0xFu; }
#define XB_SPIN(cond, bar) do { unsigned _sp = 0; while (cond) { __builtin_amdgcn_s_sleep(1); \
    if ((++_sp & 255u) == 0u) { if (xb_ld(&(bar)[XB_TMO])) break; if (_sp > XB_SPIN_CAP) { atomicAdd(&(bar)[XB_TMO], 1u); break; } } } } while (0)
struct XcdBarrier { unsigned* bar; unsigned x; volatile LAS unsigned* st; };
__device__ __forceinline__ XcdBarrier xcd_barrier_post(unsigned* bar, volatile LAS unsigned* st, const int tid) {
    XcdBarrier b; b.bar = bar; b.x = xb_xcc_id(); b.st = st;
    if (tid == 0) (void)xb_add(&bar[XB_XCNT(b.x)], 1u);
    return b;
}
__device__ __forceinline__ void xcd_barrier_complete(unsigned* bar, unsigned x, unsigned& nloc, unsigned& nx) {
    const unsigned G = gridDim.x * gridDim.y * gridDim.z;
    unsigned sum, cnt, mine, sp = 0u;
    for (;;) {
        sum = 0u; cnt = 0u; mine = 0u;
#pragma unroll
        for (unsigned j = 0; j < 16; ++j) { const unsigned c = xb_ld(&bar[XB_XCNT(j)]); sum += c; cnt += (c > 0u) ? 1u : 0u; mine = (j == x) ? c : mine; }
        if (sum == G) break;
        __builtin_amdgcn_s_sleep(1);
        if ((++sp & 255u) == 0u) { if (xb_ld(&bar[XB_TMO])) break; if (sp > XB_SPIN_CAP) { atomicAdd(&bar[XB_TMO], 1u); break; } }
    }
    nloc = mine > 0u ? mine : 1u; nx = cnt > 0u ? cnt : 1u;
}
__device__ __forceinline__ void xcd_barrier(const XcdBarrier& b, const int tid) {
    asm volatile("s_waitcnt vmcnt(0)" ::: "memory");
    __syncthreads();
    if (tid == 0) {
        unsigned* bar = b.bar;
        __builtin_amdgcn_s_waitcnt(0);
        unsigned nloc = b.st[0], nx = b.st[1];
        if (nloc == 0u) { xcd_barrier_complete(bar, b.x, nloc, nx); b.st[0] = nloc; b.st[1] = nx; }
        const unsigned old = xb_add(&bar[XB_XSUB(b.x)], 1u);
        const unsigned gen = old / nloc;
        if (old + 1u == (gen + 1u) * nloc) {
            __builtin_amdgcn_fence(__ATOMIC_RELEASE, "agent");
            asm volatile("s_waitcnt vmcnt(0)" ::: "memory");
            const unsigned og = xb_add(&bar[XB_TOP], 1u);
            const unsigned tg = og / nx;
            if (og + 1u == (tg + 1u) * nx) xb_add(&bar[XB_TOPGEN], 1u);
            else XB_SPIN(xb_ld(&bar[XB_TOPGEN]) == tg, bar);
            __builtin_amdgcn_fence(__ATOMIC_ACQUIRE, "agent");
            xb_add(&bar[XB_XGEN(b.x)], 1u);
            asm volatile("s_waitcnt vmcnt(0)" ::: "memory");
        } else {
            XB_SPIN(xb_ld(&bar[XB_XGEN(b.x)]) == gen, bar);
            __builtin_amdgcn_fence(__ATOMIC_ACQUIRE, "agent");
            asm volatile("s_waitcnt vmcnt(0)" ::: "memory");
        }
    }
    __syncthreads();
}

enum { K_PRO = 0, K_PRE, K_G1, K_A1, K_A2, K_DOWN, K_MID, K_UQKV, K_MLA, K_OUTP, K_POST1, K_FF1, K_FF2, K_POST2 };
constexpr int N_PHASES = 2 + 2 * 8 + 2 * 9;
#ifndef EN_MASK
#define EN_MASK 0xFFFFFFFFu
#endif
#define ENB(k) (((EN_MASK) >> (k)) & 1u)
#ifndef DUP_MASK
#define DUP_MASK 0u
#endif
#ifndef BAR_REPS
#define BAR_REPS 1
#endif

__global__ void __launch_bounds__(NTHREADS, 2) mega_fwd(Args args) {
    extern __shared__ __attribute__((aligned(16))) unsigned char lds_raw[];
    LAS unsigned char* lds = (LAS unsigned char*)lds_raw;
    const int lo = args.ph_lo, hi = args.ph_hi;
    const int wave_s = __builtin_amdgcn_readfirstlane((int)(threadIdx.x >> 6));
#define MY_TID(dst) do { int _l; asm volatile("v_mbcnt_lo_u32_b32 %0, -1, 0\n\tv_mbcnt_hi_u32_b32 %0, -1, %0" : "=v"(_l)); dst = wave_s * 64 + _l; } while (0)
    {
        int tid0; MY_TID(tid0);
        volatile LAS unsigned* bst = (volatile LAS unsigned*)(lds + LDS_BYTES - 64);
        if (tid0 < 2) bst[tid0] = 0u;
        __syncthreads();
        (void)xcd_barrier_post((unsigned*)(args.ws + WS_CTL), bst, tid0);
    }
    for (int p = lo; p < hi; ++p) {
        int kind, l;
        if (p == 0) { kind = K_PRO; l = 0; }
        else if (p == 1) { kind = K_PRE; l = 0; }
        else {
            const int q = p - 2, pair = q / 17, r = q - pair * 17;
            if (r < 8) { l = 2 * pair; kind = (r == 0) ? K_G1 : (r == 1) ? K_A1 : (r == 2) ? K_A2 : (r == 3) ? K_OUTP : (r == 4) ? K_POST1 : (r == 5) ? K_FF1 : (r == 6) ? K_FF2 : K_POST2; }
            else { const int r2 = r - 8; l = 2 * pair + 1; kind = (r2 == 0) ? K_DOWN : (r2 == 1) ? K_MID : (r2 == 2) ? K_UQKV : (r2 == 3) ? K_MLA : (r2 == 4) ? K_OUTP : (r2 == 5) ? K_POST1 : (r2 == 6) ? K_FF1 : (r2 == 7) ? K_FF2 : K_POST2; }
        }
        const int reps = ((DUP_MASK >> kind) & 1u) ? 2 : 1;
        for (int rep = 0; rep < reps; ++rep) {
        if (rep) __syncthreads();
        Ctx cx; cx.ws = args.ws; cx.out = args.out; cx.z = 0; MY_TID(cx.tid); cx.bid = blockIdx.x; cx.G = gridDim.x;
        asm volatile("" : "+s"(cx.ws), "+s"(cx.out), "+s"(cx.z), "+s"(kind), "+s"(l), "+v"(cx.tid), "+s"(cx.bid), "+s"(cx.G));
        unsigned char* ws = cx.ws;
        const int i = l >> 1, G = cx.G, bid = cx.bid;
        switch (kind) {
        case K_PRO: if (ENB(0)) prologue(args, cx, lds); break;
        case K_PRE: if (ENB(1)) pre_rows(args, cx, 0); break;
        case K_G1: if (ENB(2)) {
            pg8::Gemm g{(const bf16_t*)(ws + WS_H), (const bf16_t*)(ws + WS_WIN) + (size_t)i * NPROJ_PAD * D, T, NPROJ_PAD, D, D, D, NPROJ_PAD / 256, 0};
            pg8::StaticOrder S; S.init(T, NPROJ_PAD, G, bid);
            pg8::EpiProj E{(bf16_t*)(ws + WS_PROJ), cx.out, i};
            pg8::gemm_phase<pg8::EpiProj, pg8::StaticOrder>(lds, g, S, E, cx.tid);
        } break;
        case K_A1:
            for (int u = bid; u < 768; u += G) { if (u < 384) { if (ENB(3)) swa_unit(args, cx, lds, i, u); } else { if (ENB(4)) gla_local_unit(args, cx, lds, i, u - 384); } }
            break;
        case K_A2:
            if (G == 256) {
                if (bid < 128) { if (ENB(5)) gla_out_unit(args, cx, lds, i, 256 + bid); }
                else { for (int q = 0; q < 2; ++q) if (ENB(5)) gla_out_unit(args, cx, lds, i, (bid - 128) + 128 * q); }
            } else { for (int u = bid; u < 384; u += G) if (ENB(5)) gla_out_unit(args, cx, lds, i, u); }
            break;
        case K_MID: if (ENB(7)) mla_mid(args, cx, i); break;
        case K_UQKV: if (ENB(8)) {
            for (int s = 0; s < 2; ++s) {
                pg8::Gemm g;
                if (s == 0) g = pg8::Gemm{(const bf16_t*)(ws + WS_CQ), (const bf16_t*)(ws + WS_WUQ) + (size_t)i * 1536 * 384, T, 1536, 384, 384, 384, 6, 0};
                else        g = pg8::Gemm{(const bf16_t*)(ws + WS_CKV), (const bf16_t*)(ws + WS_WUKV) + (size_t)i * 2048 * 256, T + 1024, 2048, 256, 256, 256, 8, 0};
                pg8::StaticOrder S; S.init(g.M, g.N, G, (s == 0 || G != 256) ? bid : ((bid + 144) & 255));
                pg8::EpiBf16<0> E{s == 0 ? (bf16_t*)(ws + WS_Q) : (bf16_t*)(ws + WS_KVX), g.N};
                pg8::gemm_phase<pg8::EpiBf16<0>, pg8::StaticOrder>(lds, g, S, E, cx.tid);
            }
        } break;
        case K_MLA: if (ENB(9)) { for (int u = bid; u < 768; u += G) mla_unit(args, cx, lds, u); } break;
        case K_DOWN: case K_OUTP: case K_FF2: if (ENB(10)) {
            pg8::Gemm g; pg8::EpiF32 E;
            if (kind == K_DOWN) {
                g = pg8::Gemm{(const bf16_t*)(ws + WS_H), (const bf16_t*)(ws + WS_WDOWN) + (size_t)i * NDOWN_PAD * D, T, 2 * NDOWN_PAD, D / 2, D, D / 2, NDOWN_PAD / 256, D / 2};
                E = pg8::EpiF32{(float*)(ws + WS_OUT), NDOWN_PAD, NDOWN_PAD / 256, DOWN_SPLIT};
            } else if (kind == K_OUTP) {
                const bf16_t* Wt = (l & 1) ? (const bf16_t*)(ws + WS_WO) + (size_t)i * D * D : (const bf16_t*)(ws + WS_WOUT) + (size_t)i * D * D;
                g = pg8::Gemm{(const bf16_t*)(ws + WS_MIX), Wt, T, 2 * D, D / 2, D, D / 2, 4, D / 2};
                E = pg8::EpiF32{(float*)(ws + WS_OUT), D, 4, OUT_SPLIT};
            } else {
                g = pg8::Gemm{(const bf16_t*)(ws + WS_U), (const bf16_t*)(ws + WS_WFF2) + (size_t)l * FF * D, T, 2 * D, FF / 2, FF, FF / 2, 4, FF / 2};
                E = pg8::EpiF32{(float*)(ws + WS_OUT), D, 4, OUT_SPLIT};
            }
            pg8::StaticOrder S; S.init(g.M, g.N, G, bid);
            pg8::gemm_phase<pg8::EpiF32, pg8::StaticOrder>(lds, g, S, E, cx.tid);
        } break;
        case K_FF1: if (ENB(12)) {
            pg8::Gemm g{(const bf16_t*)(ws + WS_H), (const bf16_t*)(ws + WS_WFF1) + (size_t)l * FF * D, T, FF, D, D, D, FF / 256, 0};
            pg8::StaticOrder S; S.init(T, FF, G, bid);
            pg8::EpiBf16<1> E{(bf16_t*)(ws + WS_U), FF};
            pg8::gemm_phase<pg8::EpiBf16<1>, pg8::StaticOrder>(lds, g, S, E, cx.tid);
        } break;
        case K_POST1: if (ENB(11)) {
            const float* MODL = (const float*)(ws + WS_MOD) + (size_t)l * 3 * 6144; const float* gN = args.in[12 + cx.z] + (size_t)l * 4 * D;
            post_rows(args, cx, l == 0, MODL + 2 * D, gN + D, true, gN + 2 * D, MODL + 3 * D, MODL + 4 * D);
        } break;
        case K_POST2: if (ENB(14)) {
            const float* MODL = (const float*)(ws + WS_MOD) + (size_t)l * 3 * 6144; const float* gN = args.in[12 + cx.z] + (size_t)l * 4 * D;
            const float* MODN = MODL + 3 * 6144; const float* gNn = gN + 4 * D;
            post_rows(args, cx, false, MODL + 5 * D, gN + 3 * D, l < 3, gNn, MODN, MODN + D);
        } break;
        default: break;
        }
        }
        if (p + 1 < hi) { if (p == lo) cg::this_grid().sync(); else { XcdBarrier xb; xb.bar = (unsigned*)(args.ws + WS_CTL); xb.x = xb_xcc_id(); xb.st = (volatile LAS unsigned*)(lds + LDS_BYTES - 64); int tidb; MY_TID(tidb); for (int br = 0; br < BAR_REPS; ++br) xcd_barrier(xb, tidb); } }
    }
}

extern "C" void kernel_launch(void* const* d_in, const int* in_sizes, int n_in, void* d_out, int out_size, void* d_ws, size_t ws_size, hipStream_t stream) {
    static int grid = 0;
    if (grid == 0) {
        int dev = 0, cus = 0, per_cu = 0;
        hipGetDevice(&dev);
        hipDeviceGetAttribute(&cus, hipDeviceAttributeMultiprocessorCount, dev);
        hipFuncSetAttribute((const void*)mega_fwd, hipFuncAttributeMaxDynamicSharedMemorySize, LDS_BYTES);
        hipOccupancyMaxActiveBlocksPerMultiprocessor(&per_cu, (const void*)mega_fwd, NTHREADS, LDS_BYTES);
        if (per_cu < 1) { fprintf(stderr, "kernel_launch: occupancy query says %d blocks per CU\n", per_cu); per_cu = 1; }
        (void)hipGetLastError();
        grid = cus;
        if (ws_size < 256 * MiB) fprintf(stderr, "kernel_launch: workspace too small (%zu)\n", ws_size);
    }
    (void)hipMemsetAsync((char*)d_ws + WS_CTL, 0, CTL_BYTES, stream);
    Args a{};
    for (int i = 0; i < 29; ++i) a.in[i] = (const float*)d_in[i];
    a.out = (float*)d_out; a.ws = (unsigned char*)d_ws;
#if MK_ONE_LAUNCH
    a.ph_lo = 0; a.ph_hi = N_PHASES;
    void* kargs[] = {&a};
    hipError_t e = hipLaunchCooperativeKernel((const void*)mega_fwd, dim3(grid), dim3(NTHREADS), kargs, LDS_BYTES, stream);
    if (e != hipSuccess) fprintf(stderr, "cooperative launch failed: %s (grid %d)\n", hipGetErrorString(e), grid);
#else
    for (int p = 0; p < N_PHASES; ++p) {
        a.ph_lo = p; a.ph_hi = p + 1;
        hipLaunchKernelGGL(mega_fwd, dim3(grid), dim3(NTHREADS), LDS_BYTES, stream, a);
    }
#endif
}
```

Before: 1.584 ms.

## Batch post-norm rows, retile attention keys, rebalance attention/MLA unit assignment, drop grid sync

Processes three rows per wave in the post-norm pass so their reductions interleave, and adds a dry-run path that writes scratch output when a phase is duplicated. Parameterises the attention key tile, adds cross-lane softmax-sum reductions via permlane swaps, and assigns SWA/GLA and MLA units to blocks statically for a 256-block grid. It also replaces the first cooperative grid sync with the XCD barrier and moves the base-pointer offset trick onto pointer arithmetic. These changes are meant to cut dependency stalls, load imbalance and barrier cost, but the sync change and the static split assume a specific grid size and schedule.

Result: faster. 1.516 ms (-4.3%).

```diff
diff --git a/kernel.hip b/kernel.hip
--- a/kernel.hip
+++ b/kernel.hip
@@ -9,6 +9,7 @@
 #endif
 
 #define LAS __attribute__((address_space(3)))
+#define GAS __attribute__((address_space(1)))
 typedef unsigned short bf16_t;
 typedef short bf16x8 __attribute__((ext_vector_type(8)));
 typedef float f32x4 __attribute__((ext_vector_type(4)));
@@ -50,6 +51,11 @@
     for (int o = 1; o < 64; o <<= 1) v += __shfl_xor(v, o);
     return v;
 }
+__device__ __forceinline__ float xor16_max(float x) { const unsigned u = __builtin_bit_cast(unsigned, x); auto r = __builtin_amdgcn_permlane16_swap(u, u, false, false); return fmaxf(__builtin_bit_cast(float, (unsigned)r[0]), __builtin_bit_cast(float, (unsigned)r[1])); }
+__device__ __forceinline__ float xor32_max(float x) { const unsigned u = __builtin_bit_cast(unsigned, x); auto r = __builtin_amdgcn_permlane32_swap(u, u, false, false); return fmaxf(__builtin_bit_cast(float, (unsigned)r[0]), __builtin_bit_cast(float, (unsigned)r[1])); }
+__device__ __forceinline__ float xor16_add(float x) { const unsigned u = __builtin_bit_cast(unsigned, x); auto r = __builtin_amdgcn_permlane16_swap(u, u, false, false); return __builtin_bit_cast(float, (unsigned)r[0]) + __builtin_bit_cast(float, (unsigned)r[1]); }
+__device__ __forceinline__ float xor32_add(float x) { const unsigned u = __builtin_bit_cast(unsigned, x); auto r = __builtin_amdgcn_permlane32_swap(u, u, false, false); return __builtin_bit_cast(float, (unsigned)r[0]) + __builtin_bit_cast(float, (unsigned)r[1]); }
+__device__ __forceinline__ unsigned cvtpk(float lo, float hi) { unsigned r; asm volatile("v_cvt_pk_bf16_f32 %0, %1, %2" : "=v"(r) : "v"(lo), "v"(hi)); return r; }
 __device__ __forceinline__ float silu_f(float x) { return x / (1.f + __expf(-x)); }
 
 namespace pg8 {
@@ -244,14 +250,14 @@
 struct MatDesc { const float* W; bf16_t* WT; int K, N, npad, ksub, items; };
 __device__ __forceinline__ MatDesc get_mat(const Args& a, const Ctx& cx, int mi) {
     MatDesc m; unsigned char* ws = cx.ws;
-    if (mi < 4)       { m.W = a.in[13 + cx.z] + (size_t)mi * D * FF; m.WT = (bf16_t*)(ws + WS_WFF1) + (size_t)mi * FF * D; m.K = D; m.N = FF; m.npad = FF; m.ksub = D; }
-    else if (mi < 8)  { const int l = mi - 4; m.W = a.in[14 + cx.z] + (size_t)l * FF * D; m.WT = (bf16_t*)(ws + WS_WFF2) + (size_t)l * FF * D; m.K = FF; m.N = D; m.npad = D; m.ksub = FF / 2; }
-    else if (mi < 10) { const int i = mi - 8; m.W = a.in[15 + cx.z] + (size_t)i * D * NPROJ; m.WT = (bf16_t*)(ws + WS_WIN) + (size_t)i * NPROJ_PAD * D; m.K = D; m.N = NPROJ; m.npad = NPROJ_PAD; m.ksub = D; }
-    else if (mi < 12) { const int i = mi - 10; m.W = a.in[22 + cx.z] + (size_t)i * D * D; m.WT = (bf16_t*)(ws + WS_WOUT) + (size_t)i * D * D; m.K = D; m.N = D; m.npad = D; m.ksub = D / 2; }
-    else if (mi < 14) { const int i = mi - 12; m.W = a.in[23 + cx.z] + (size_t)i * D * NDOWN; m.WT = (bf16_t*)(ws + WS_WDOWN) + (size_t)i * NDOWN_PAD * D; m.K = D; m.N = NDOWN; m.npad = NDOWN_PAD; m.ksub = D / 2; }
-    else if (mi < 16) { const int i = mi - 14; m.W = a.in[26 + cx.z] + (size_t)i * 384 * 1536; m.WT = (bf16_t*)(ws + WS_WUQ) + (size_t)i * 1536 * 384; m.K = 384; m.N = 1536; m.npad = 1536; m.ksub = 384; }
-    else if (mi < 18) { const int i = mi - 16; m.W = a.in[27 + cx.z] + (size_t)i * 256 * 2048; m.WT = (bf16_t*)(ws + WS_WUKV) + (size_t)i * 2048 * 256; m.K = 256; m.N = 2048; m.npad = 2048; m.ksub = 256; }
-    else              { const int i = mi - 18; m.W = a.in[28 + cx.z] + (size_t)i * D * D; m.WT = (bf16_t*)(ws + WS_WO) + (size_t)i * D * D; m.K = D; m.N = D; m.npad = D; m.ksub = D / 2; }
+    if (mi < 4)       { m.W = (a.in[13] + cx.z) + (size_t)mi * D * FF; m.WT = (bf16_t*)(ws + WS_WFF1) + (size_t)mi * FF * D; m.K = D; m.N = FF; m.npad = FF; m.ksub = D; }
+    else if (mi < 8)  { const int l = mi - 4; m.W = (a.in[14] + cx.z) + (size_t)l * FF * D; m.WT = (bf16_t*)(ws + WS_WFF2) + (size_t)l * FF * D; m.K = FF; m.N = D; m.npad = D; m.ksub = FF / 2; }
+    else if (mi < 10) { const int i = mi - 8; m.W = (a.in[15] + cx.z) + (size_t)i * D * NPROJ; m.WT = (bf16_t*)(ws + WS_WIN) + (size_t)i * NPROJ_PAD * D; m.K = D; m.N = NPROJ; m.npad = NPROJ_PAD; m.ksub = D; }
+    else if (mi < 12) { const int i = mi - 10; m.W = (a.in[22] + cx.z) + (size_t)i * D * D; m.WT = (bf16_t*)(ws + WS_WOUT) + (size_t)i * D * D; m.K = D; m.N = D; m.npad = D; m.ksub = D / 2; }
+    else if (mi < 14) { const int i = mi - 12; m.W = (a.in[23] + cx.z) + (size_t)i * D * NDOWN; m.WT = (bf16_t*)(ws + WS_WDOWN) + (size_t)i * NDOWN_PAD * D; m.K = D; m.N = NDOWN; m.npad = NDOWN_PAD; m.ksub = D / 2; }
+    else if (mi < 16) { const int i = mi - 14; m.W = (a.in[26] + cx.z) + (size_t)i * 384 * 1536; m.WT = (bf16_t*)(ws + WS_WUQ) + (size_t)i * 1536 * 384; m.K = 384; m.N = 1536; m.npad = 1536; m.ksub = 384; }
+    else if (mi < 18) { const int i = mi - 16; m.W = (a.in[27] + cx.z) + (size_t)i * 256 * 2048; m.WT = (bf16_t*)(ws + WS_WUKV) + (size_t)i * 2048 * 256; m.K = 256; m.N = 2048; m.npad = 2048; m.ksub = 256; }
+    else              { const int i = mi - 18; m.W = (a.in[28] + cx.z) + (size_t)i * D * D; m.WT = (bf16_t*)(ws + WS_WO) + (size_t)i * D * D; m.K = D; m.N = D; m.npad = D; m.ksub = D / 2; }
     m.items = (m.K / 64) * (m.N / 32);
     return m;
 }
@@ -262,12 +268,12 @@
     {
         LAS float* sc = (LAS float*)lds;
         LAS float* red = (LAS float*)(lds + 12288);
-        for (int i = tid; i < 3 * D; i += NTHREADS) { const int g = i >> 10, k = i & 1023; const float v = (g == 0) ? a.in[9 + cx.z][k] : a.in[8 + cx.z][(g - 1) * D + k]; sc[i] = silu_f(v); }
+        for (int i = tid; i < 3 * D; i += NTHREADS) { const int g = i >> 10, k = i & 1023; const float v = (g == 0) ? (a.in[9] + cx.z)[k] : (a.in[8] + cx.z)[(g - 1) * D + k]; sc[i] = silu_f(v); }
         __syncthreads();
         float* MOD = (float*)(ws + WS_MOD);
         for (int it = bid; it < 4 * 48; it += G) {
             const int l = it / 48, jb = it % 48, jq = tid & 31, kg = tid >> 5, j = jb * 128 + jq * 4;
-            const float* wp = a.in[10 + cx.z] + ((size_t)l * D + kg * 64) * 6144 + j;
+            const float* wp = (a.in[10] + cx.z) + ((size_t)l * D + kg * 64) * 6144 + j;
             f32x4 a0 = {0.f, 0.f, 0.f, 0.f}, a1 = a0, a2 = a0;
 #pragma unroll 8
             for (int k = 0; k < 64; ++k) { const f32x4 w = *(const f32x4*)(wp + (size_t)k * 6144); const int kk = kg * 64 + k;
@@ -278,7 +284,7 @@
             if (tid < 384) { const int g = tid >> 7, jj = tid & 127; float s = 0.f;
 #pragma unroll
                 for (int q = 0; q < 16; ++q) s += red[(q * 3 + g) * 128 + jj];
-                MOD[((size_t)l * 3 + g) * 6144 + jb * 128 + jj] = s + a.in[11 + cx.z][(size_t)l * 6144 + jb * 128 + jj]; }
+                MOD[((size_t)l * 3 + g) * 6144 + jb * 128 + jj] = s + (a.in[11] + cx.z)[(size_t)l * 6144 + jb * 128 + jj]; }
             __syncthreads();
         }
     }
@@ -310,7 +316,7 @@
         for (size_t x = gt; x < (size_t)2 * 2 * 512 * 128 / 4; x += NGT) {
             const size_t e = x * 4; const int b = (int)(e / (2 * 65536)), i = (int)(e / 65536) & 1; const size_t r = e % 65536;
             const size_t d = ((size_t)(i * 2 + b)) * 65536 + r;
-            const f32x4 k = *(const f32x4*)(a.in[4 + cx.z] + e), v = *(const f32x4*)(a.in[5 + cx.z] + e);
+            const f32x4 k = *(const f32x4*)((a.in[4] + cx.z) + e), v = *(const f32x4*)((a.in[5] + cx.z) + e);
             *(u32x2*)(csk + d) = (u32x2){pk2(k[0], k[1]), pk2(k[2], k[3])};
             *(u32x2*)(csv + d) = (u32x2){pk2(v[0], v[1]), pk2(v[2], v[3])};
         }
@@ -322,10 +328,10 @@
 __device__ __forceinline__ void pre_rows(const Args& a, const Ctx& cx, int l) {
     const int lane = cx.tid & 63, gw = cx.bid * NWAVES + (cx.tid >> 6), NGW = cx.G * NWAVES;
     const float* MOD = (const float*)(cx.ws + WS_MOD) + (size_t)l * 3 * 6144;
-    const float* gA = a.in[12 + cx.z] + (size_t)l * 4 * D;
+    const float* gA = (a.in[12] + cx.z) + (size_t)l * 4 * D;
     bf16_t* H = (bf16_t*)(cx.ws + WS_H);
     for (int r = gw; r < T; r += NGW) {
-        const float* xr = (r < TP) ? a.in[0 + cx.z] + (size_t)r * D : a.in[1 + cx.z] + (size_t)(r - TP) * D;
+        const float* xr = (r < TP) ? (a.in[0] + cx.z) + (size_t)r * D : (a.in[1] + cx.z) + (size_t)(r - TP) * D;
         const float* m = MOD + (size_t)mod_group(r) * 6144;
         f32x4 v[4]; float s = 0.f;
 #pragma unroll
@@ -340,34 +346,52 @@
 }
 
 __device__ __forceinline__ void post_rows(const Args& a, const Ctx& cx, bool x_from_input, const float* gate_base  , const float* gB,
-                                          bool has_next, const float* gC, const float* shift_base, const float* scale_base) {
+                                          bool has_next, const float* gC, const float* shift_base, const float* scale_base, bool dry) {
+    constexpr int RB = 3;
     const int lane = cx.tid & 63, gw = cx.bid * NWAVES + (cx.tid >> 6), NGW = cx.G * NWAVES;
     const float* OUT = (const float*)(cx.ws + WS_OUT);
-    bf16_t* H = (bf16_t*)(cx.ws + WS_H);
-    for (int r = gw; r < T; r += NGW) {
-        const float* xr = x_from_input ? ((r < TP) ? a.in[0 + cx.z] + (size_t)r * D : a.in[1 + cx.z] + (size_t)(r - TP) * D) : cx.out + (size_t)r * D;
-        const size_t mg = (size_t)mod_group(r) * 6144;
-        f32x4 o[4], x[4]; float s = 0.f;
-#pragma unroll
-        for (int j = 0; j < 4; ++j) { const int c = lane * 4 + 256 * j;
-            o[j] = *(const f32x4*)(OUT + (size_t)r * D + c) + *(const f32x4*)(OUT + OUT_SPLIT + (size_t)r * D + c);
-            x[j] = *(const f32x4*)(xr + c);
-            s += o[j][0] * o[j][0] + o[j][1] * o[j][1] + o[j][2] * o[j][2] + o[j][3] * o[j][3]; }
-        const float rstd = rsqrtf(wave_sum(s) * (1.f / D) + EPS);
-        float s2 = 0.f;
-#pragma unroll
-        for (int j = 0; j < 4; ++j) { const int c = lane * 4 + 256 * j;
-            const f32x4 g = *(const f32x4*)(gB + c), gt = *(const f32x4*)(gate_base + mg + c);
-            x[j] = x[j] + gt * (o[j] * rstd * g);
-            *(f32x4*)(cx.out + (size_t)r * D + c) = x[j];
-            s2 += x[j][0] * x[j][0] + x[j][1] * x[j][1] + x[j][2] * x[j][2] + x[j][3] * x[j][3]; }
+    bf16_t* H = dry ? (bf16_t*)(cx.ws + WS_U + 24 * MiB) : (bf16_t*)(cx.ws + WS_H);
+    float* xout = dry ? (float*)(cx.ws + WS_U) : cx.out;
+    for (int rb = gw * RB; rb < T; rb += NGW * RB) {
+        f32x4 o[RB][4], x[RB][4]; float s[RB], s2[RB]; size_t mg[RB];
+#pragma unroll
+        for (int q = 0; q < RB; ++q) { const int r = (rb + q < T) ? rb + q : T - 1;
+            const float* xr = x_from_input ? ((r < TP) ? (a.in[0] + cx.z) + (size_t)r * D : (a.in[1] + cx.z) + (size_t)(r - TP) * D) : cx.out + (size_t)r * D;
+            mg[q] = (size_t)mod_group(r) * 6144;
+#pragma unroll
+            for (int j = 0; j < 4; ++j) { const int c = lane * 4 + 256 * j;
+                o[q][j] = *(const f32x4*)(OUT + (size_t)r * D + c) + *(const f32x4*)(OUT + OUT_SPLIT + (size_t)r * D + c);
+                x[q][j] = *(const f32x4*)(xr + c); } }
+#pragma unroll
+        for (int q = 0; q < RB; ++q) { float t = 0.f;
+#pragma unroll
+            for (int j = 0; j < 4; ++j) t += o[q][j][0] * o[q][j][0] + o[q][j][1] * o[q][j][1] + o[q][j][2] * o[q][j][2] + o[q][j][3] * o[q][j][3];
+            s[q] = t; }
+#pragma unroll
+        for (int off = 1; off < 64; off <<= 1) {
+#pragma unroll
+            for (int q = 0; q < RB; ++q) s[q] += __shfl_xor(s[q], off); }
+#pragma unroll
+        for (int q = 0; q < RB; ++q) { const int r = rb + q; const float rstd = rsqrtf(s[q] * (1.f / D) + EPS); float t = 0.f;
+#pragma unroll
+            for (int j = 0; j < 4; ++j) { const int c = lane * 4 + 256 * j;
+                const f32x4 g = *(const f32x4*)(gB + c), gt = *(const f32x4*)(gate_base + mg[q] + c);
+                x[q][j] = x[q][j] + gt * (o[q][j] * rstd * g);
+                if (r < T) *(f32x4*)(xout + (size_t)r * D + c) = x[q][j];
+                t += x[q][j][0] * x[q][j][0] + x[q][j][1] * x[q][j][1] + x[q][j][2] * x[q][j][2] + x[q][j][3] * x[q][j][3]; }
+            s2[q] = t; }
         if (has_next) {
-            const float rstd2 = rsqrtf(wave_sum(s2) * (1.f / D) + EPS);
-#pragma unroll
-            for (int j = 0; j < 4; ++j) { const int c = lane * 4 + 256 * j;
-                const f32x4 g = *(const f32x4*)(gC + c), sh = *(const f32x4*)(shift_base + mg + c), scl = *(const f32x4*)(scale_base + mg + c);
-                const f32x4 h = x[j] * rstd2 * g * (scl + 1.f) + sh;
-                *(u32x2*)(H + (size_t)r * D + c) = (u32x2){pk2(h[0], h[1]), pk2(h[2], h[3])}; }
+#pragma unroll
+            for (int off = 1; off < 64; off <<= 1) {
+#pragma unroll
+                for (int q = 0; q < RB; ++q) s2[q] += __shfl_xor(s2[q], off); }
+#pragma unroll
+            for (int q = 0; q < RB; ++q) { const int r = rb + q; const float rstd2 = rsqrtf(s2[q] * (1.f / D) + EPS);
+#pragma unroll
+                for (int j = 0; j < 4; ++j) { const int c = lane * 4 + 256 * j;
+                    const f32x4 g = *(const f32x4*)(gC + c), sh = *(const f32x4*)(shift_base + mg[q] + c), scl = *(const f32x4*)(scale_base + mg[q] + c);
+                    const f32x4 h = x[q][j] * rstd2 * g * (scl + 1.f) + sh;
+                    if (r < T) *(u32x2*)(H + (size_t)r * D + c) = (u32x2){pk2(h[0], h[1]), pk2(h[2], h[3])}; } }
         }
     }
 }
@@ -376,7 +400,7 @@
     const int lane = cx.tid & 63, gw = cx.bid * NWAVES + (cx.tid >> 6), NGW = cx.G * NWAVES;
     const float* DOWN = (const float*)(cx.ws + WS_OUT);
     bf16_t* CQ = (bf16_t*)(cx.ws + WS_CQ); bf16_t* CKV = (bf16_t*)(cx.ws + WS_CKV); bf16_t* KR = (bf16_t*)(cx.ws + WS_KR);
-    const float* gq = a.in[24 + cx.z] + (size_t)i * 384; const float* gkv = a.in[25 + cx.z] + (size_t)i * 256;
+    const float* gq = (a.in[24] + cx.z) + (size_t)i * 384; const float* gkv = (a.in[25] + cx.z) + (size_t)i * 256;
     const f32x2* tab32 = (const f32x2*)(cx.ws + WS_TAB) + 64 * 16;
     for (int r = gw; r < T + 1024; r += NGW) {
         if (r < T) {
@@ -407,10 +431,10 @@
             }
         } else {
             const int rr = r - T, b = rr >> 9, j = rr & 511;
-            const float* src = a.in[6 + cx.z] + ((size_t)((b * 2 + i) * 512 + j)) * 256;
+            const float* src = (a.in[6] + cx.z) + ((size_t)((b * 2 + i) * 512 + j)) * 256;
 #pragma unroll
             for (int q = 0; q < 4; ++q) CKV[(size_t)r * 256 + lane + 64 * q] = (bf16_t)f2bf(src[lane + 64 * q]);
-            if (lane < 32) KR[(size_t)r * 32 + lane] = (bf16_t)f2bf(a.in[7 + cx.z][((size_t)((b * 2 + i) * 512 + j)) * 32 + lane]);
+            if (lane < 32) KR[(size_t)r * 32 + lane] = (bf16_t)f2bf((a.in[7] + cx.z)[((size_t)((b * 2 + i) * 512 + j)) * 32 + lane]);
         }
     }
 }
@@ -428,29 +452,31 @@
 
 template <int DQK>
 __device__ __forceinline__ void attn_unit(LAS unsigned char* lds, const AttnArgs& A, const int tid) {
-    constexpr int QS = DQK + 8, NCH = DQK / 8, NKS = DQK / 32, KCH = 64 * NCH, KPT = (KCH + NTHREADS - 1) / NTHREADS;
+    constexpr int KT = 64;
+    constexpr int QS = DQK + 8, VS = KT + 8, NCH = DQK / 8, NKS = DQK / 32, KCH = KT * NCH, KPT = (KCH + NTHREADS - 1) / NTHREADS, VPT = KT / 64, NT = KT / 16;
     LAS bf16_t* Qs = (LAS bf16_t*)lds;
     LAS bf16_t* Ks = Qs + 128 * QS;
-    LAS bf16_t* VT = Ks + 2 * 64 * QS;
+    LAS bf16_t* VT = Ks + 2 * KT * QS;
     const int lane = tid & 63, w = tid >> 6, fr = lane & 15, fq = lane >> 4;
-    const int n0 = (A.seg0.k_hi - A.seg0.k_lo) >> 6, n1 = (A.nseg > 1) ? ((A.seg1.k_hi - A.seg1.k_lo) >> 6) : 0, ntiles = n0 + n1;
+    const int n0 = (A.seg0.k_hi - A.seg0.k_lo) / KT, n1 = (A.nseg > 1) ? ((A.seg1.k_hi - A.seg1.k_lo) / KT) : 0, ntiles = n0 + n1;
     int kkey[KPT], kch[KPT];
 #pragma unroll
     for (int i = 0; i < KPT; ++i) { const int c = tid + i * NTHREADS; kkey[i] = c / NCH; kch[i] = c % NCH; }
     const int vkey = tid & 63, vch = tid >> 6;
-    u32x4 kr[KPT], kp[KPT], vr; int pf_kt = 0, pf_rope = 0, pf_mask = 0;
-#define ATT_PREFETCH(j) do { const bool s0_ = (j) < n0; const KSeg S = s0_ ? A.seg0 : A.seg1; const int kt = s0_ ? (A.seg0.k_lo + 64 * (j)) : (A.seg1.k_lo + 64 * ((j) - n0)); \
+    u32x4 kr[KPT], kp[KPT], vr[VPT]; int pf_kt = 0, pf_rope = 0, pf_mask = 0;
+#define ATT_PREFETCH(j) do { const bool s0_ = (j) < n0; const KSeg S = s0_ ? A.seg0 : A.seg1; const int kt = s0_ ? (A.seg0.k_lo + KT * (j)) : (A.seg1.k_lo + KT * ((j) - n0)); \
         _Pragma("unroll") for (int i = 0; i < KPT; ++i) if (tid + i * NTHREADS < KCH) { const int d0 = kch[i] * 8; \
             if (DQK == 96 && kch[i] >= 8) kr[i] = *(const u32x4*)(S.K2 + (size_t)(kt + kkey[i]) * S.k2stride + (d0 - 64)); \
             else { const bf16_t* src = S.K + (size_t)(kt + kkey[i]) * S.kstride; kr[i] = *(const u32x4*)(src + d0); if (DQK == 64 && S.rope) kp[i] = *(const u32x4*)(src + (d0 ^ 16)); } } \
-        vr = *(const u32x4*)(S.V + (size_t)(kt + vkey) * S.vstride + vch * 8); pf_kt = kt; pf_rope = S.rope; pf_mask = S.mask; } while (0)
-#define ATT_WRITE(buf) do { LAS bf16_t* Kb = Ks + (buf) * 64 * QS; LAS bf16_t* Vb = VT + (buf) * 64 * 72; \
+        _Pragma("unroll") for (int i = 0; i < VPT; ++i) vr[i] = *(const u32x4*)(S.V + (size_t)(kt + vkey + 64 * i) * S.vstride + vch * 8); \
+        pf_kt = kt; pf_rope = S.rope; pf_mask = S.mask; } while (0)
+#define ATT_WRITE(buf) do { LAS bf16_t* Kb = Ks + (buf) * KT * QS; LAS bf16_t* Vb = VT + (buf) * 64 * VS; \
         _Pragma("unroll") for (int i = 0; i < KPT; ++i) if (tid + i * NTHREADS < KCH) { u32x4 v = kr[i]; \
             if (DQK == 64 && pf_rope) { const int t = pf_kt + kkey[i], ch = kch[i], half = ch >> 2, p = (ch >> 1) & 1, f0 = (ch & 1) * 8, pos = half ? (t & 63) : (t >> 6); v = rope8(v, kp[i], p, A.tab64 + pos * 16 + f0); } \
             *(LAS u32x4*)(Kb + kkey[i] * QS + kch[i] * 8) = v; } \
-        { LAS bf16_t* dst = Vb + (vch * 8) * 72 + vkey; const u32x4 v = vr; \
-          dst[0 * 72] = (bf16_t)(v.x & 0xffff); dst[1 * 72] = (bf16_t)(v.x >> 16); dst[2 * 72] = (bf16_t)(v.y & 0xffff); dst[3 * 72] = (bf16_t)(v.y >> 16); \
-          dst[4 * 72] = (bf16_t)(v.z & 0xffff); dst[5 * 72] = (bf16_t)(v.z >> 16); dst[6 * 72] = (bf16_t)(v.w & 0xffff); dst[7 * 72] = (bf16_t)(v.w >> 16); } } while (0)
+        _Pragma("unroll") for (int i = 0; i < VPT; ++i) { LAS bf16_t* dst = Vb + (vch * 8) * VS + vkey + 64 * i; const u32x4 v = vr[i]; \
+          dst[0 * VS] = (bf16_t)(v.x & 0xffff); dst[1 * VS] = (bf16_t)(v.x >> 16); dst[2 * VS] = (bf16_t)(v.y & 0xffff); dst[3 * VS] = (bf16_t)(v.y >> 16); \
+          dst[4 * VS] = (bf16_t)(v.z & 0xffff); dst[5 * VS] = (bf16_t)(v.z >> 16); dst[6 * VS] = (bf16_t)(v.w & 0xffff); dst[7 * VS] = (bf16_t)(v.w >> 16); } } while (0)
     ATT_PREFETCH(0);
     __syncthreads();
     for (int c = tid; c < 128 * NCH; c += NTHREADS) {
@@ -471,43 +497,43 @@
     bf16x8 Qf[NKS];
 #pragma unroll
     for (int ks = 0; ks < NKS; ++ks) Qf[ks] = *(const LAS bf16x8*)(Qs + (w * 16 + fr) * QS + ks * 32 + fq * 8);
-    float m = A.m0, l = A.l0;
+    const float scl2 = A.scale * 1.4426950408889634f;
+    float m = (A.m0 > -1e29f) ? A.m0 * 1.4426950408889634f : A.m0, l = (fq == 0) ? A.l0 : 0.f;
     f32x4 Oa[4];
 #pragma unroll
     for (int dt = 0; dt < 4; ++dt) Oa[dt] = (f32x4){0.f, 0.f, 0.f, 0.f};
     const int qp = A.qpos0 + w * 16 + fr;
     for (int j = 0; j < ntiles; ++j) {
-        const LAS bf16_t* Kb = Ks + (j & 1) * 64 * QS; const LAS bf16_t* Vb = VT + (j & 1) * 64 * 72;
-        f32x4 st[4];
-#pragma unroll
-        for (int nt = 0; nt < 4; ++nt) { st[nt] = (f32x4){0.f, 0.f, 0.f, 0.f};
+        const LAS bf16_t* Kb = Ks + (j & 1) * KT * QS; const LAS bf16_t* Vb = VT + (j & 1) * 64 * VS;
+        f32x4 st[NT];
+#pragma unroll
+        for (int nt = 0; nt < NT; ++nt) { st[nt] = (f32x4){0.f, 0.f, 0.f, 0.f};
 #pragma unroll
             for (int ks = 0; ks < NKS; ++ks) { const bf16x8 kf = *(const LAS bf16x8*)(Kb + (nt * 16 + fr) * QS + ks * 32 + fq * 8); st[nt] = MFMA16(kf, Qf[ks], st[nt]); } }
         float mx = -1e30f;
 #pragma unroll
-        for (int nt = 0; nt < 4; ++nt)
-#pragma unroll
-            for (int jj = 0; jj < 4; ++jj) { float sc = st[nt][jj] * A.scale;
+        for (int nt = 0; nt < NT; ++nt)
+#pragma unroll
+            for (int jj = 0; jj < 4; ++jj) { float sc = st[nt][jj] * scl2;
                 if (cur_mask) { const int kpos = cur_kt + nt * 16 + fq * 4 + jj; const int dd = qp - kpos; if (dd > 128 || dd < -128) sc = -1e30f; }
                 st[nt][jj] = sc; mx = fmaxf(mx, sc); }
-        mx = fmaxf(mx, __shfl_xor(mx, 16)); mx = fmaxf(mx, __shfl_xor(mx, 32));
-        const float mn = fmaxf(m, mx), alpha = __expf(m - mn);
+        mx = xor16_max(mx); mx = xor32_max(mx);
+        const float mn = fmaxf(m, mx), alpha = __builtin_amdgcn_exp2f(m - mn);
         float rs = 0.f;
 #pragma unroll
-        for (int nt = 0; nt < 4; ++nt)
-#pragma unroll
-            for (int jj = 0; jj < 4; ++jj) { const float pe = __expf(st[nt][jj] - mn); st[nt][jj] = pe; rs += pe; }
-        rs += __shfl_xor(rs, 16); rs += __shfl_xor(rs, 32);
+        for (int nt = 0; nt < NT; ++nt)
+#pragma unroll
+            for (int jj = 0; jj < 4; ++jj) { const float pe = __builtin_amdgcn_exp2f(st[nt][jj] - mn); st[nt][jj] = pe; rs += pe; }
         l = l * alpha + rs; m = mn;
 #pragma unroll
         for (int dt = 0; dt < 4; ++dt) Oa[dt] = Oa[dt] * alpha;
 #pragma unroll
-        for (int kk = 0; kk < 2; ++kk) {
-            u32x4 pb; pb.x = pk2(st[2 * kk][0], st[2 * kk][1]); pb.y = pk2(st[2 * kk][2], st[2 * kk][3]); pb.z = pk2(st[2 * kk + 1][0], st[2 * kk + 1][1]); pb.w = pk2(st[2 * kk + 1][2], st[2 * kk + 1][3]);
+        for (int kk = 0; kk < KT / 32; ++kk) {
+            u32x4 pb; pb.x = cvtpk(st[2 * kk][0], st[2 * kk][1]); pb.y = cvtpk(st[2 * kk][2], st[2 * kk][3]); pb.z = cvtpk(st[2 * kk + 1][0], st[2 * kk + 1][1]); pb.w = cvtpk(st[2 * kk + 1][2], st[2 * kk + 1][3]);
             const bf16x8 pf = __builtin_bit_cast(bf16x8, pb);
 #pragma unroll
             for (int dt = 0; dt < 4; ++dt) {
-                const LAS bf16_t* vp = Vb + (dt * 16 + fr) * 72 + 32 * kk + fq * 4;
+                const LAS bf16_t* vp = Vb + (dt * 16 + fr) * VS + 32 * kk + fq * 4;
                 const u32x2 v0 = *(const LAS u32x2*)vp, v1 = *(const LAS u32x2*)(vp + 16);
                 const u32x4 vv = {v0.x, v0.y, v1.x, v1.y};
                 Oa[dt] = MFMA16(__builtin_bit_cast(bf16x8, vv), pf, Oa[dt]);
@@ -518,6 +544,7 @@
     }
 #undef ATT_PREFETCH
 #undef ATT_WRITE
+    l = xor16_add(l); l = xor32_add(l);
     const float inv = 1.f / l;
     bf16_t* op = A.O + (size_t)(w * 16 + fr) * A.ostride + fq * 4;
 #pragma unroll
@@ -532,7 +559,7 @@
     if (u < 128) {
         const int b = u >> 6, hq = (u >> 3) & 7, qt = u & 7, kv = hq >> 2, row0 = TP + b * 1024, q0 = qt * 128;
         A.Q = PROJ + (size_t)(row0 + q0) * NPROJ_PAD + C_QB + hq * 64; A.qpos0 = q0; A.qrope = 1; A.nseg = 2;
-        A.m0 = a.in[21 + cx.z][i * 8 + hq];
+        A.m0 = (a.in[21] + cx.z)[i * 8 + hq];
         const bf16_t* csk = (const bf16_t*)(cx.ws + WS_CSK) + ((size_t)(i * 2 + b)) * 65536 + kv * 64;
         const bf16_t* csv = (const bf16_t*)(cx.ws + WS_CSV) + ((size_t)(i * 2 + b)) * 65536 + kv * 64;
         A.seg0 = KSeg{csk, 128, nullptr, 0, csv, 128, 0, 512, 0, 0};
@@ -542,7 +569,7 @@
     } else {
         const int v = u - 128, b = v >> 4, hq = (v >> 1) & 7, qt = v & 1, kv = hq >> 2, row0 = b * 256, q0 = qt * 128;
         A.Q = PROJ + (size_t)(row0 + q0) * NPROJ_PAD + C_QB + hq * 64; A.qpos0 = q0; A.qrope = 0; A.nseg = 1;
-        A.m0 = a.in[21 + cx.z][i * 8 + hq];
+        A.m0 = (a.in[21] + cx.z)[i * 8 + hq];
         A.seg0 = KSeg{PROJ + (size_t)row0 * NPROJ_PAD + C_KB + kv * 64, NPROJ_PAD, nullptr, 0, PROJ + (size_t)row0 * NPROJ_PAD + C_VB + kv * 64, NPROJ_PAD, 0, 256, 0, 0};
         A.seg1 = A.seg0;
         A.O = MIX + (size_t)(row0 + q0) * D + 512 + hq * 64;
@@ -588,8 +615,8 @@
     { const int t = tid >> 3, j0 = (tid & 7) * 4; const u32x2 v = *(const u32x2*)(PROJ + (size_t)(tok0 + t) * NPROJ_PAD + C_LO + j0);
       LO[t * 32 + j0] = bflo(v.x); LO[t * 32 + j0 + 1] = bfhi(v.x); LO[t * 32 + j0 + 2] = bflo(v.y); LO[t * 32 + j0 + 3] = bfhi(v.y); }
     for (int x = tid; x < 1024; x += NTHREADS) { const int r = x >> 6, d = x & 63;
-        WF[x] = a.in[16 + cx.z][((size_t)i * 16 + r) * 256 + h * 64 + d]; WB[x] = a.in[18 + cx.z][((size_t)i * 16 + r) * 256 + h * 64 + d]; }
-    if (tid < 64) { BF[tid] = a.in[17 + cx.z][i * 256 + h * 64 + tid]; BB[tid] = a.in[19 + cx.z][i * 256 + h * 64 + tid]; }
+        WF[x] = (a.in[16] + cx.z)[((size_t)i * 16 + r) * 256 + h * 64 + d]; WB[x] = (a.in[18] + cx.z)[((size_t)i * 16 + r) * 256 + h * 64 + d]; }
+    if (tid < 64) { BF[tid] = (a.in[17] + cx.z)[i * 256 + h * 64 + tid]; BB[tid] = (a.in[19] + cx.z)[i * 256 + h * 64 + tid]; }
     __syncthreads();
     { const int d = tid & 63, tg = tid >> 6;
       LAS float* SEG = (LAS float*)(lds + GL_LO + 8192 + 8192 + 1024);
@@ -671,7 +698,7 @@
     {
         const int d = tid >> 3, e0 = (tid & 7) * 16;
         f32x4 Sf[4], Sb[4];
-        if (samp) { const float* s0f = a.in[2 + cx.z] + ((size_t)((b * 2 + i) * 4 + h)) * 8192 + d * 128 + e0; const float* s0b = a.in[3 + cx.z] + ((size_t)((b * 2 + i) * 4 + h)) * 8192 + d * 128 + e0;
+        if (samp) { const float* s0f = (a.in[2] + cx.z) + ((size_t)((b * 2 + i) * 4 + h)) * 8192 + d * 128 + e0; const float* s0b = (a.in[3] + cx.z) + ((size_t)((b * 2 + i) * 4 + h)) * 8192 + d * 128 + e0;
 #pragma unroll
             for (int q = 0; q < 4; ++q) { Sf[q] = *(const f32x4*)(s0f + q * 4); Sb[q] = *(const f32x4*)(s0b + q * 4); } }
         else {
@@ -762,7 +789,7 @@
         ss += __shfl_xor(ss, 1); ss += __shfl_xor(ss, 2); ss += __shfl_xor(ss, 4);
         const float rstd = rsqrtf(ss * (1.f / 128.f) + EPS);
         const bf16_t* gp = PROJ + (size_t)(tok0 + t) * NPROJ_PAD + C_GA + h * 128 + e0;
-        const float* gg = a.in[20 + cx.z] + i * 128 + e0;
+        const float* gg = (a.in[20] + cx.z) + i * 128 + e0;
         float gt[16]; unpack8(*(const u32x4*)gp, gt); unpack8(*(const u32x4*)(gp + 8), gt + 8);
 #pragma unroll
         for (int e = 0; e < 16; ++e) o[e] = o[e] * rstd * gg[e] * silu_f(gt[e]);
@@ -871,8 +898,9 @@
         const int reps = ((DUP_MASK >> kind) & 1u) ? 2 : 1;
         for (int rep = 0; rep < reps; ++rep) {
         if (rep) __syncthreads();
-        Ctx cx; cx.ws = args.ws; cx.out = args.out; cx.z = 0; MY_TID(cx.tid); cx.bid = blockIdx.x; cx.G = gridDim.x;
-        asm volatile("" : "+s"(cx.ws), "+s"(cx.out), "+s"(cx.z), "+s"(kind), "+s"(l), "+v"(cx.tid), "+s"(cx.bid), "+s"(cx.G));
+        Ctx cx; cx.z = 0; MY_TID(cx.tid); cx.bid = blockIdx.x; cx.G = gridDim.x;
+        asm volatile("" : "+s"(cx.z), "+s"(kind), "+s"(l), "+v"(cx.tid), "+s"(cx.bid), "+s"(cx.G));
+        cx.ws = args.ws + cx.z; cx.out = args.out + cx.z;
         unsigned char* ws = cx.ws;
         const int i = l >> 1, G = cx.G, bid = cx.bid;
         switch (kind) {
@@ -885,7 +913,11 @@
             pg8::gemm_phase<pg8::EpiProj, pg8::StaticOrder>(lds, g, S, E, cx.tid);
         } break;
         case K_A1:
-            for (int u = bid; u < 768; u += G) { if (u < 384) { if (ENB(3)) swa_unit(args, cx, lds, i, u); } else { if (ENB(4)) gla_local_unit(args, cx, lds, i, u - 384); } }
+            if (G == 256) {
+                if (bid < 128) { if (ENB(3)) swa_unit(args, cx, lds, i, bid); if (ENB(4)) gla_local_unit(args, cx, lds, i, bid); }
+                else { const int q = bid - 128; if (ENB(3)) { swa_unit(args, cx, lds, i, 128 + 2 * q); swa_unit(args, cx, lds, i, 128 + 2 * q + 1); }
+                       if (ENB(4)) { gla_local_unit(args, cx, lds, i, 128 + 2 * q); gla_local_unit(args, cx, lds, i, 128 + 2 * q + 1); } }
+            } else { for (int u = bid; u < 768; u += G) { if (u < 384) { if (ENB(3)) swa_unit(args, cx, lds, i, u); } else { if (ENB(4)) gla_local_unit(args, cx, lds, i, u - 384); } } }
             break;
         case K_A2:
             if (G == 256) {
@@ -904,7 +936,14 @@
                 pg8::gemm_phase<pg8::EpiBf16<0>, pg8::StaticOrder>(lds, g, S, E, cx.tid);
             }
         } break;
-        case K_MLA: if (ENB(9)) { for (int u = bid; u < 768; u += G) mla_unit(args, cx, lds, u); } break;
+        case K_MLA: if (ENB(9)) {
+            if (G == 256) {
+                const int xcd = bid & 7, slot = bid >> 3, id = xcd * 4 + (slot >> 3);
+                mla_unit(args, cx, lds, id * 8 + (slot & 7));
+                mla_unit(args, cx, lds, 256 + 2 * bid);
+                mla_unit(args, cx, lds, 256 + 2 * bid + 1);
+            } else { for (int u = bid; u < 768; u += G) mla_unit(args, cx, lds, u); }
+        } break;
         case K_DOWN: case K_OUTP: case K_FF2: if (ENB(10)) {
             pg8::Gemm g; pg8::EpiF32 E;
             if (kind == K_DOWN) {
@@ -928,18 +967,18 @@
             pg8::gemm_phase<pg8::EpiBf16<1>, pg8::StaticOrder>(lds, g, S, E, cx.tid);
         } break;
         case K_POST1: if (ENB(11)) {
-            const float* MODL = (const float*)(ws + WS_MOD) + (size_t)l * 3 * 6144; const float* gN = args.in[12 + cx.z] + (size_t)l * 4 * D;
-            post_rows(args, cx, l == 0, MODL + 2 * D, gN + D, true, gN + 2 * D, MODL + 3 * D, MODL + 4 * D);
+            const float* MODL = (const float*)(ws + WS_MOD) + (size_t)l * 3 * 6144; const float* gN = (args.in[12] + cx.z) + (size_t)l * 4 * D;
+            post_rows(args, cx, l == 0, MODL + 2 * D, gN + D, true, gN + 2 * D, MODL + 3 * D, MODL + 4 * D, rep + 1 < reps);
         } break;
         case K_POST2: if (ENB(14)) {
-            const float* MODL = (const float*)(ws + WS_MOD) + (size_t)l * 3 * 6144; const float* gN = args.in[12 + cx.z] + (size_t)l * 4 * D;
+            const float* MODL = (const float*)(ws + WS_MOD) + (size_t)l * 3 * 6144; const float* gN = (args.in[12] + cx.z) + (size_t)l * 4 * D;
             const float* MODN = MODL + 3 * 6144; const float* gNn = gN + 4 * D;
-            post_rows(args, cx, false, MODL + 5 * D, gN + 3 * D, l < 3, gNn, MODN, MODN + D);
+            post_rows(args, cx, false, MODL + 5 * D, gN + 3 * D, l < 3, gNn, MODN, MODN + D, rep + 1 < reps);
         } break;
         default: break;
         }
         }
-        if (p + 1 < hi) { if (p == lo) cg::this_grid().sync(); else { XcdBarrier xb; xb.bar = (unsigned*)(args.ws + WS_CTL); xb.x = xb_xcc_id(); xb.st = (volatile LAS unsigned*)(lds + LDS_BYTES - 64); int tidb; MY_TID(tidb); for (int br = 0; br < BAR_REPS; ++br) xcd_barrier(xb, tidb); } }
+        if (p + 1 < hi) { if (hi < 0) cg::this_grid().sync(); else { XcdBarrier xb; xb.bar = (unsigned*)(args.ws + WS_CTL); xb.x = xb_xcc_id(); xb.st = (volatile LAS unsigned*)(lds + LDS_BYTES - 64); int tidb; MY_TID(tidb); for (int br = 0; br < BAR_REPS; ++br) xcd_barrier(xb, tidb); } }
     }
 }
 
```
